# Kernel optimization log

Measured on AMD Instinct MI355X. Metric: run time of the kernel, lower is better.

## Reference

```python
"""Hybrid parallel-head-group backbone for a diffusion / flow-matching generator over latent tokens.

Four trunk layers. In each layer one RMSNorm + adaLN-modulated input feeds a single combined input
projection whose columns are split among four parallel token mixers, each a quarter of the mixing width:
  A  bidirectional chunked gated linear attention (GLA, low-rank data-dependent forget gate), 4 heads
  B  Conformer convolution module (GLU -> depthwise conv width 31 -> LayerNorm -> swish)
  C  short gated convolution (B * conv3(C * h))
  D  multi-head latent attention (low-rank q / kv, decoupled 2-D axial rotary key), 4 heads
Mixer outputs are concatenated and pass through one output projection, followed by an adaLN-gated
residual add and an adaLN-modulated SwiGLU FFN. Context tokens are an un-noised prefix using the same
weights, modulated by c_ctx, and read only context; latent tokens read context and latent.

Inputs:  x (BATCH, SEQ, D_MODEL), c (BATCH, D_MODEL), ctx (BATCH, CTX_LEN, D_MODEL), c_ctx (D_MODEL,),
         per-layer parameters stacked on a leading DEPTH axis.
Output:  latent stream (BATCH, SEQ, D_MODEL) after the final RMSNorm.
"""
import jax, jax.numpy as jnp
from jax import lax
import numpy as np

D_MODEL = 2048
BATCH = 2
SEQ = 4096
DEPTH = 4

GRID_W = 64
CTX_LEN = 256
EPS = 1e-6

D_MIX = D_MODEL
GLA_HEADS = 4
GLA_DK = 128
GLA_DV = 128
GLA_W = GLA_HEADS * GLA_DV
GLA_GATE_RANK = 16
GLA_GATE_NORM = 16.0
GLA_CHUNK = 64
CONF_W = 512
CONF_KERNEL = 31
SC_W = 512
SC_KERNEL = 3
MLA_HEADS = 4
MLA_NOPE = 128
MLA_ROPE = 64
MLA_V = 128
MLA_Q_RANK = 384
MLA_KV_RANK = 128
Q_BLOCK = 128
AXIS_DIM = MLA_ROPE // 2
ROPE_FREQS = AXIS_DIM // 2
ROPE_BASE = 10000.0
D_FF = -(-8 * D_MODEL // (3 * 256)) * 256

IN_SIZES = (GLA_HEADS * GLA_DK, GLA_HEADS * GLA_DK, GLA_W, GLA_W, GLA_GATE_RANK, GLA_GATE_RANK,
            CONF_W, CONF_W,
            SC_W, SC_W, SC_W,
            MLA_Q_RANK, MLA_KV_RANK, MLA_ROPE)
IN_W = sum(IN_SIZES)
IN_SPLITS = tuple(int(s) for s in np.cumsum(IN_SIZES)[:-1])


def rms_norm(x, g):
    xf = x.astype(jnp.float32)
    y = xf * lax.rsqrt(jnp.mean(xf * xf, axis=-1, keepdims=True) + EPS)
    return (y * g.astype(jnp.float32)).astype(x.dtype)


def layer_norm(x, g, b):
    xf = x.astype(jnp.float32)
    mu = jnp.mean(xf, axis=-1, keepdims=True)
    xc = xf - mu
    y = xc * lax.rsqrt(jnp.mean(xc * xc, axis=-1, keepdims=True) + EPS)
    return (y * g.astype(jnp.float32) + b.astype(jnp.float32)).astype(x.dtype)


def depthwise_conv(u, w):
    return lax.conv_general_dilated(u, w[:, None, :].astype(u.dtype), window_strides=(1,), padding='SAME',
                                    dimension_numbers=('NWC', 'WIO', 'NWC'),
                                    feature_group_count=u.shape[-1])


def to_heads(t, d):
    return jnp.swapaxes(t.reshape(t.shape[0], t.shape[1], -1, d), 1, 2)


def rope_tables(L):
    rows = L // GRID_W
    row = jnp.repeat(jnp.arange(rows, dtype=jnp.float32), GRID_W)
    col = jnp.tile(jnp.arange(GRID_W, dtype=jnp.float32), rows)
    inv = ROPE_BASE ** (-jnp.arange(ROPE_FREQS, dtype=jnp.float32) * 2.0 / AXIS_DIM)
    ang = jnp.stack([row[:, None] * inv, col[:, None] * inv], axis=1)
    return jnp.cos(ang), jnp.sin(ang)


def apply_rope(t, cos, sin):
    tr = t.reshape(t.shape[:-1] + (2, 2, ROPE_FREQS)).astype(jnp.float32)
    t1, t2 = tr[..., 0, :], tr[..., 1, :]
    out = jnp.stack([t1 * cos - t2 * sin, t2 * cos + t1 * sin], axis=-2)
    return out.reshape(t.shape).astype(t.dtype)


def gla_chunked(q, k, v, logd, s0):
    """Chunked gated linear attention. q,k,logd (B,H,L,DK); v (B,H,L,DV); s0 (B,H,DK,DV).
    S_t = diag(exp(logd_t)) S_{t-1} + k_t^T v_t ; o_t = q_t S_t. Returns (o, S_final)."""
    q, k, v, logd = (t.astype(jnp.float32) for t in (q, k, v, logd))
    b_, h_, L, _ = q.shape
    n = L // GLA_CHUNK

    def chunks(t):
        return jnp.moveaxis(t.reshape(b_, h_, n, GLA_CHUNK, t.shape[-1]), 2, 0)

    idx = jnp.arange(GLA_CHUNK)
    lower = (idx[:, None] >= idx[None, :])[..., None]

    def step(s, inp):
        qi, ki, vi, gi = inp
        bcum = jnp.cumsum(gi, axis=2)
        o_inter = jnp.einsum('bhcd,bhde->bhce', qi * jnp.exp(bcum), s)
        diff = bcum[:, :, :, None, :] - bcum[:, :, None, :, :]
        decay = jnp.where(lower, jnp.exp(jnp.minimum(diff, 0.0)), 0.0)
        scores = jnp.einsum('bhid,bhjd,bhijd->bhij', qi, ki, decay)
        o_intra = jnp.einsum('bhij,bhje->bhie', scores, vi)
        blast = bcum[:, :, -1:, :]
        s_new = jnp.exp(blast[:, :, 0, :])[..., None] * s + jnp.einsum(
            'bhcd,bhce->bhde', ki * jnp.exp(blast - bcum), vi)
        return s_new, o_inter + o_intra

    s_fin, oc = lax.scan(step, s0.astype(jnp.float32), (chunks(q), chunks(k), chunks(v), chunks(logd)))
    return jnp.moveaxis(oc, 0, 2).reshape(b_, h_, L, -1), s_fin


def gla_mixer(zc, zl, fg_up, fg_b, onorm_g, need_ctx):
    def prep(z):
        q, k, v, g, lr_f, lr_b = z
        q = to_heads(q, GLA_DK) * (GLA_DK ** -0.5)
        lds = [to_heads(jax.nn.log_sigmoid((lr @ fg_up[d] + fg_b[d]).astype(jnp.float32)) / GLA_GATE_NORM,
                        GLA_DK) for d, lr in enumerate((lr_f, lr_b))]
        return q, to_heads(k, GLA_DK), to_heads(v, GLA_DV), g, lds

    qc, kc, vc, gc, ldc = prep(zc)
    ql, kl, vl, gl, ldl = prep(zl)
    flip = lambda t: jnp.flip(t, axis=2)
    zero = jnp.zeros(qc.shape[:2] + (GLA_DK, GLA_DV), jnp.float32)
    oc_f, s_cf = gla_chunked(qc, kc, vc, ldc[0], zero)
    ol_f, _ = gla_chunked(ql, kl, vl, ldl[0], s_cf)
    oc_b, s_cb = gla_chunked(flip(qc), flip(kc), flip(vc), flip(ldc[1]), zero)
    ol_b, _ = gla_chunked(flip(ql), flip(kl), flip(vl), flip(ldl[1]), s_cb)

    def finish(o, g):
        o = rms_norm(o, onorm_g)
        o = jnp.swapaxes(o, 1, 2).reshape(g.shape[0], g.shape[1], GLA_W)
        return (o * jax.nn.silu(g.astype(jnp.float32))).astype(g.dtype)

    out_l = finish(ol_f + flip(ol_b), gl)
    out_c = finish(oc_f + flip(oc_b), gc) if need_ctx else None
    return out_c, out_l


def conformer_conv(a, gate, dw, dw_b, ln_g, ln_b):
    u = a * jax.nn.sigmoid(gate)
    u = depthwise_conv(u, dw) + dw_b
    return jax.nn.silu(layer_norm(u, ln_g, ln_b))


def short_conv(bg, cg, h, dw):
    return bg * depthwise_conv(cg * h, dw)


def block_attention(qn, qr, kn, kr, v):
    """qn (B,Lq,H,NOPE), qr (B,Lq,H,ROPE), kn (B,Lk,H,NOPE), kr (B,Lk,ROPE) shared over heads,
    v (B,Lk,H,V). Dense softmax swept over 128-query blocks. Returns (B,Lq,H*V)."""
    b_, lq, h_, _ = qn.shape
    nb = lq // Q_BLOCK
    scale = (MLA_NOPE + MLA_ROPE) ** -0.5

    def blk(args):
        qn_b, qr_b = args
        s = jnp.einsum('bqhd,bkhd->bhqk', qn_b, kn) + jnp.einsum('bqhr,bkr->bhqk', qr_b, kr)
        p = jax.nn.softmax(s.astype(jnp.float32) * scale, axis=-1).astype(v.dtype)
        return jnp.einsum('bhqk,bkhd->bqhd', p, v)

    split = lambda t: jnp.moveaxis(t.reshape(b_, nb, Q_BLOCK, h_, t.shape[-1]), 1, 0)
    out = lax.map(blk, (split(qn), split(qr)))
    return jnp.moveaxis(out, 0, 1).reshape(b_, lq, h_ * MLA_V)


def mla_mixer(zc, zl, q_norm_g, kv_norm_g, w_uq, w_ukv, cos, sin, need_ctx):
    def project(z):
        cq, ckv, kr = z
        b_, n = cq.shape[:2]
        q = (rms_norm(cq, q_norm_g) @ w_uq).reshape(b_, n, MLA_HEADS, MLA_NOPE + MLA_ROPE)
        kv = (rms_norm(ckv, kv_norm_g) @ w_ukv).reshape(b_, n, MLA_HEADS, MLA_NOPE + MLA_V)
        return q[..., :MLA_NOPE], q[..., MLA_NOPE:], kv[..., :MLA_NOPE], kr, kv[..., MLA_NOPE:]

    qn_c, qr_c, kn_c, kr_c, v_c = project(zc)
    qn_l, qr_l, kn_l, kr_l, v_l = project(zl)
    qr_l = apply_rope(qr_l, cos[:, None], sin[:, None])
    kr_l = apply_rope(kr_l, cos, sin)
    out_l = block_attention(qn_l, qr_l, jnp.concatenate([kn_c, kn_l], axis=1),
                            jnp.concatenate([kr_c, kr_l], axis=1), jnp.concatenate([v_c, v_l], axis=1))
    out_c = block_attention(qn_c, qr_c, kn_c, kr_c, v_c) if need_ctx else None
    return out_c, out_l


def swiglu(h, w1, w3, w2):
    return (jax.nn.silu(h @ w1) * (h @ w3)) @ w2


def trunk_layer(x, ctx, mod_l, mod_c, p, cos, sin, need_ctx):
    sh1, sc1, g1, sh2, sc2, g2 = jnp.split(mod_l[:, None, :], 6, axis=-1)
    csh1, csc1, cg1, csh2, csc2, cg2 = jnp.split(mod_c, 6, axis=-1)
    n_ctx = ctx.shape[1]
    hl = rms_norm(x, p['norm1_g']) * (1 + sc1) + sh1
    hc = rms_norm(ctx, p['norm1_g']) * (1 + csc1) + csh1
    z = jnp.concatenate([hc, hl], axis=1) @ p['w_in']
    zc = jnp.split(z[:, :n_ctx], IN_SPLITS, axis=-1)
    zl = jnp.split(z[:, n_ctx:], IN_SPLITS, axis=-1)

    gla_c, gla_l = gla_mixer(zc[0:6], zl[0:6], p['gla_fg_up'], p['gla_fg_b'], p['gla_onorm_g'], need_ctx)
    conf = lambda zz: conformer_conv(zz[6], zz[7], p['conf_dw'], p['conf_dw_b'], p['conf_ln_g'], p['conf_ln_b'])
    sconv = lambda zz: short_conv(zz[8], zz[9], zz[10], p['sc_dw'])
    mla_c, mla_l = mla_mixer(zc[11:14], zl[11:14], p['mla_q_norm_g'], p['mla_kv_norm_g'],
                             p['mla_w_uq'], p['mla_w_ukv'], cos, sin, need_ctx)

    o_l = jnp.concatenate([gla_l, conf(zl), sconv(zl), mla_l], axis=-1) @ p['w_out']
    x = x + g1 * o_l
    x = x + g2 * swiglu(rms_norm(x, p['norm2_g']) * (1 + sc2) + sh2, p['ffn_w1'], p['ffn_w3'], p['ffn_w2'])
    if need_ctx:
        o_c = jnp.concatenate([gla_c, conf(zc), sconv(zc), mla_c], axis=-1) @ p['w_out']
        ctx = ctx + cg1 * o_c
        ctx = ctx + cg2 * swiglu(rms_norm(ctx, p['norm2_g']) * (1 + csc2) + csh2,
                                 p['ffn_w1'], p['ffn_w3'], p['ffn_w2'])
    return x, ctx


def setup_inputs(seed: int = 0) -> dict:
    key = jax.random.key(seed)
    ks = iter(jax.random.split(key, 32))
    D = D_MODEL
    nrm = lambda shape, scale: jax.random.normal(next(ks), shape, jnp.float32) * scale
    gain = lambda shape: 1.0 + nrm(shape, 0.05)
    return {
        "x": nrm((BATCH, SEQ, D), 1.0),
        "c": nrm((BATCH, D), 1.0),
        "ctx": nrm((BATCH, CTX_LEN, D), 1.0),
        "c_ctx": nrm((D,), 1.0),
        "norm1_g": gain((DEPTH, D)),
        "w_mod": nrm((DEPTH, D, 6 * D), 0.5 * D ** -0.5),
        "b_mod": nrm((DEPTH, 6 * D), 0.02),
        "w_in": nrm((DEPTH, D, IN_W), D ** -0.5),
        "gla_fg_up": nrm((DEPTH, 2, GLA_GATE_RANK, GLA_HEADS * GLA_DK), GLA_GATE_RANK ** -0.5),
        "gla_fg_b": nrm((DEPTH, 2, GLA_HEADS * GLA_DK), 0.1),
        "gla_onorm_g": gain((DEPTH, GLA_DV)),
        "conf_dw": nrm((DEPTH, CONF_KERNEL, CONF_W), CONF_KERNEL ** -0.5),
        "conf_dw_b": nrm((DEPTH, CONF_W), 0.02),
        "conf_ln_g": gain((DEPTH, CONF_W)),
        "conf_ln_b": nrm((DEPTH, CONF_W), 0.02),
        "sc_dw": nrm((DEPTH, SC_KERNEL, SC_W), SC_KERNEL ** -0.5),
        "mla_q_norm_g": gain((DEPTH, MLA_Q_RANK)),
        "mla_kv_norm_g": gain((DEPTH, MLA_KV_RANK)),
        "mla_w_uq": nrm((DEPTH, MLA_Q_RANK, MLA_HEADS * (MLA_NOPE + MLA_ROPE)), MLA_Q_RANK ** -0.5),
        "mla_w_ukv": nrm((DEPTH, MLA_KV_RANK, MLA_HEADS * (MLA_NOPE + MLA_V)), MLA_KV_RANK ** -0.5),
        "w_out": nrm((DEPTH, D_MIX, D), D_MIX ** -0.5),
        "norm2_g": gain((DEPTH, D)),
        "ffn_w1": nrm((DEPTH, D, D_FF), D ** -0.5),
        "ffn_w3": nrm((DEPTH, D, D_FF), D ** -0.5),
        "ffn_w2": nrm((DEPTH, D_FF, D), D_FF ** -0.5),
        "final_norm_g": gain((D,)),
    }


def reference(x, c, ctx, c_ctx, norm1_g, w_mod, b_mod, w_in, gla_fg_up, gla_fg_b, gla_onorm_g,
              conf_dw, conf_dw_b, conf_ln_g, conf_ln_b, sc_dw, mla_q_norm_g, mla_kv_norm_g,
              mla_w_uq, mla_w_ukv, w_out, norm2_g, ffn_w1, ffn_w3, ffn_w2, final_norm_g):
    cos, sin = rope_tables(x.shape[1])
    c_act = jax.nn.silu(c)
    cc_act = jax.nn.silu(c_ctx)
    for i in range(DEPTH):
        mod_l = c_act @ w_mod[i] + b_mod[i]
        mod_c = cc_act @ w_mod[i] + b_mod[i]
        p = dict(norm1_g=norm1_g[i], w_in=w_in[i], gla_fg_up=gla_fg_up[i], gla_fg_b=gla_fg_b[i],
                 gla_onorm_g=gla_onorm_g[i], conf_dw=conf_dw[i], conf_dw_b=conf_dw_b[i],
                 conf_ln_g=conf_ln_g[i], conf_ln_b=conf_ln_b[i], sc_dw=sc_dw[i],
                 mla_q_norm_g=mla_q_norm_g[i], mla_kv_norm_g=mla_kv_norm_g[i], mla_w_uq=mla_w_uq[i],
                 mla_w_ukv=mla_w_ukv[i], w_out=w_out[i], norm2_g=norm2_g[i], ffn_w1=ffn_w1[i],
                 ffn_w3=ffn_w3[i], ffn_w2=ffn_w2[i])
        x, ctx = trunk_layer(x, ctx, mod_l, mod_c, p, cos, sin, need_ctx=(i < DEPTH - 1))
    return rms_norm(x, final_norm_g)
```

## Files before the change

### kernel.hip

```cpp
#include <hip/hip_runtime.h>
#include <cstdio>
#include <cstdint>

#ifndef MK_MULTI
#define MK_MULTI 0
#endif

#ifndef PH_MASK
#define PH_MASK 0xFFFFFFFFu
#endif
#define PHM(b) ((PH_MASK >> (b)) & 1u)
#ifndef PROBE_ID
#define PROBE_ID 0
#endif
#define PREP(id) (PROBE_ID == (id) ? 2 : 1)
#define LAS __attribute__((address_space(3)))
#define GAS __attribute__((address_space(1)))
typedef unsigned short bf16_t;
typedef short bf16x8 __attribute__((ext_vector_type(8)));
typedef short s16x4 __attribute__((ext_vector_type(4)));
typedef float f32x4 __attribute__((ext_vector_type(4)));
typedef float f32x2 __attribute__((ext_vector_type(2)));
typedef float f32x16 __attribute__((ext_vector_type(16)));
typedef unsigned u32x4 __attribute__((ext_vector_type(4)));
typedef unsigned u32x2 __attribute__((ext_vector_type(2)));

constexpr int DM = 2048, NB = 2, SEQ = 4096, CTX = 256, DEPTH = 4, DFF = 5632;
constexpr int ML = NB * SEQ, MC = NB * CTX, MT = ML + MC;
constexpr int INW = 5216, INWP = 5376;
constexpr int ZQ = 0, ZK = 512, ZV = 1024, ZG = 1536, ZLR = 2048, ZCA = 2080, ZCG = 2592, ZSB = 3104, ZSC = 3616, ZSH = 4128, ZCQ = 4640, ZCKV = 5024, ZKR = 5152;
constexpr int NUP = 1792, KUP = 512;
constexpr int NCH = 68;
constexpr float EPS = 1e-6f;

constexpr size_t al256(size_t x) { return (x + 255) / 256 * 256; }
constexpr size_t WS_CTL = 0, CTL_BYTES = 1u << 20;
constexpr size_t WS_ROPE = WS_CTL + CTL_BYTES;
constexpr size_t WS_MODP = WS_ROPE + 8192;
constexpr size_t WS_MODV = WS_MODP + al256((size_t)8 * 4 * 3 * 12288 * 4);
constexpr size_t WS_RSTAT = WS_MODV + al256((size_t)4 * 3 * 6 * 2048 * 4);
constexpr size_t WS_WIN = WS_RSTAT + al256((size_t)4 * MT * 2 * 4);
constexpr size_t WS_WOUT = WS_WIN + (size_t)4 * INWP * DM * 2;
constexpr size_t WS_W13 = WS_WOUT + (size_t)4 * DM * DM * 2;
constexpr size_t WS_W2 = WS_W13 + (size_t)4 * 2 * DFF * DM * 2;
constexpr size_t WS_WUP = WS_W2 + (size_t)4 * DM * DFF * 2;
constexpr size_t WS_XRES = WS_WUP + (size_t)4 * NUP * KUP * 2;
constexpr size_t WS_H = WS_XRES + (size_t)MT * DM * 4;
constexpr size_t WS_Z = WS_H + (size_t)MT * DM * 2;
constexpr size_t WS_QKV = WS_Z + (size_t)MT * INWP * 2;
constexpr size_t WS_MIX = WS_QKV + (size_t)MT * NUP * 2;
constexpr size_t WS_U = WS_MIX + (size_t)MT * DM * 2;
constexpr size_t WS_GU = WS_U + (size_t)MT * DFF * 2;
constexpr size_t WS_GD = WS_GU + (size_t)16 * NCH * 16384 * 4;
constexpr size_t WS_GS = WS_GD + (size_t)16 * NCH * 128 * 4;
constexpr size_t WS_OP = WS_GS + (size_t)16 * NCH * 16384 * 2;
constexpr size_t WS_LSE = WS_OP + (size_t)2 * ML * 512 * 4;
constexpr size_t WS_END = WS_LSE + (size_t)2 * ML * 4 * 4;

constexpr int LDS_MAIN = 131072, LDS_MISC = LDS_MAIN, LDS_BYTES = LDS_MAIN + 1024;

__device__ __forceinline__ unsigned cvt_pk_bf16(float lo, float hi) { unsigned r; asm volatile("v_cvt_pk_bf16_f32 %0, %1, %2" : "=v"(r) : "v"(lo), "v"(hi)); return r; }
__device__ __forceinline__ float bf2f(unsigned short b) { return __uint_as_float(((unsigned)b) << 16); }
__device__ __forceinline__ float bflo(unsigned w) { return __uint_as_float(w << 16); }
__device__ __forceinline__ float bfhi(unsigned w) { return __uint_as_float(w & 0xffff0000u); }
__device__ __forceinline__ unsigned short f2bf(float f) { return (unsigned short)(cvt_pk_bf16(f, 0.f) & 0xffffu); }
__device__ __forceinline__ float wave_sum(float v) {
#pragma unroll
    for (int o = 1; o < 64; o <<= 1) v += __shfl_xor(v, o);
    return v;
}
__device__ __forceinline__ float sigmoidf_(float x) { return 1.0f / (1.0f + __expf(-x)); }
__device__ __forceinline__ float siluf_(float x) { return x / (1.0f + __expf(-x)); }
__device__ __forceinline__ float dot4(const f32x4& v) { return (v[0] * v[0] + v[1] * v[1]) + (v[2] * v[2] + v[3] * v[3]); }
#define LDS_WAIT() asm volatile("s_waitcnt lgkmcnt(0)" ::: "memory")
#define VM_WAIT() asm volatile("s_waitcnt vmcnt(0)" ::: "memory")

namespace pg8 {
#define PG8_LAS __attribute__((address_space(3)))
constexpr int BM = 256, BK = 64, HALF = 128, HTB = HALF * BK * 2, STAGE_BYTES = 8 * HTB, NXCD = 8, WGM = 8;
__host__ __device__ __forceinline__ int lds_byte(int r, int c) { const int st = (r >> 4) * 2 + (c >> 5), rr = r & 15, cc = c & 31, ob = rr * 64 + cc * 2; return st * 1024 + (ob ^ (((ob >> 9) & 1) << 5)); }
__host__ __device__ __forceinline__ void stage_rc(int b, int& R, int& C) { const int st = b / 1024, sb = b % 1024, swz = sb ^ (((sb >> 9) & 1) << 5); R = (st >> 1) * 16 + swz / 64; C = (st & 1) * 32 + (swz % 64) / 2; }
__host__ __device__ __forceinline__ int perm32(int rho) { const int n = rho >> 4, i = rho & 15; return 8 * (i >> 2) + 4 * n + (i & 3); }
struct Unit { int pm, pn, ks; };
struct Gemm { const bf16_t* A; const bf16_t* Bt; int M, N, K, lda, ldb; };
struct StaticOrder {
    int nM, nN, nwg, G, c;
    __host__ __device__ void init(int M, int N, int G_, int c_) { nM = M / BM; nN = N / BM; nwg = nM * nN; G = G_; c = c_; }
    __host__ __device__ bool next(int i, Unit& u) const {
        const long L = (long)i * G + c; if (L >= nwg) return false;
        int wgid = (int)L; { const int q = nwg / NXCD, r = nwg % NXCD, xcd = wgid % NXCD, off = wgid / NXCD; wgid = (xcd < r ? xcd * (q + 1) : r * (q + 1) + (xcd - r) * q) + off; }
        const int nig = WGM * nN, gid = wgid / nig, fm = gid * WGM, gsz = (nM - fm) < WGM ? (nM - fm) : WGM;
        u.pm = fm + ((wgid % nig) % gsz); u.pn = (wgid % nig) / gsz; u.ks = 0; return true;
    }
    __device__ __forceinline__ void a_ready(const Unit&) const {}
    __device__ __forceinline__ void done(const Unit&) const {}
};
template <class Epi, class Sched, bool ALIGN_EPI = true, bool SP2 = true>
__device__ __forceinline__ void gemm_phase(PG8_LAS unsigned char* lds, const Gemm g, const Sched& S, const Epi& E, const int tid) {
    const int wid = __builtin_amdgcn_readfirstlane(tid >> 6), lane = tid & 63, wr = wid >> 2, wc = wid & 3, fr = lane & 15, fq = lane >> 4;
    const int K = g.K, nt = K / BK;
    unsigned voffA[2], voffB[2];
#pragma unroll
    for (int i = 0; i < 2; ++i) { int R, C; stage_rc(tid * 16 + i * 8192, R, C); const int Rb = Epi::PERM ? ((R & ~31) + perm32(R & 31)) : R;
        voffA[i] = (unsigned)(R * g.lda + C) * 2u; voffB[i] = (unsigned)(Rb * g.ldb + C) * 2u; }
    const size_t kstep = (size_t)(BK * 2);
    const size_t hstepA = (size_t)HALF * g.lda * 2, hstepB = (size_t)HALF * g.ldb * 2;
    const size_t tstepA = 2 * hstepA, tstepB = 2 * hstepB;
    const unsigned ldsw = (unsigned)wid * 1024u;
    const int aoff = lds_byte(wr * 64 + fr, fq * 8), boff = lds_byte(wc * 32 + fr, fq * 8);
#define PG8_SA(b, h) (((b) * 2 + (h)) * HTB)
#define PG8_SB(b, h) ((4 + (b) * 2 + (h)) * HTB)
#define PG8_STAGE(bufoff, gbase, voff) do { _Pragma("unroll") for (int _i = 0; _i < 2; ++_i) \
        __builtin_amdgcn_global_load_lds((const unsigned*)((const char*)(gbase) + (voff)[_i]), (PG8_LAS unsigned*)(lds + (bufoff) + ldsw + _i * 8192), 16, 0, 0); } while (0)
#define PG8_LDA(dst, b, h) do { _Pragma("unroll") for (int m = 0; m < 4; ++m) _Pragma("unroll") for (int k = 0; k < 2; ++k) dst[m][k] = *(const PG8_LAS bf16x8*)(lds + PG8_SA(b, h) + aoff + m * 2048 + k * 1024); } while (0)
#define PG8_LDB(dst, b, h) do { _Pragma("unroll") for (int n = 0; n < 2; ++n) _Pragma("unroll") for (int k = 0; k < 2; ++k) dst[n][k] = *(const PG8_LAS bf16x8*)(lds + PG8_SB(b, h) + boff + n * 2048 + k * 1024); } while (0)
#define PG8_MMA(ai, bj, At, Bt) do { __builtin_amdgcn_s_setprio(1); _Pragma("unroll") for (int m = 0; m < 4; ++m) _Pragma("unroll") for (int n = 0; n < 2; ++n) _Pragma("unroll") for (int k = 0; k < 2; ++k) \
        acc[ai][bj][m][n] = __builtin_amdgcn_mfma_f32_16x16x32_bf16(Bt[n][k], At[m][k], acc[ai][bj][m][n], 0, 0, 0); __builtin_amdgcn_s_setprio(0); } while (0)
#define PG8_WAIT_V(n) asm volatile("s_waitcnt vmcnt(" #n ")" ::: "memory")
#define PG8_WAIT_L(n) asm volatile("s_waitcnt lgkmcnt(" #n ")" ::: "memory")
#define PG8_BAR __builtin_amdgcn_s_barrier()
#define PG8_SCHED __builtin_amdgcn_sched_barrier(0)
    Unit cur, nxt; int ui = 0;
    if (!S.next(0, cur)) return;
    f32x4 acc[2][2][4][2];
#pragma unroll
    for (int a = 0; a < 2; ++a)
#pragma unroll
        for (int b = 0; b < 2; ++b)
#pragma unroll
            for (int m = 0; m < 4; ++m)
#pragma unroll
                for (int n = 0; n < 2; ++n) acc[a][b][m][n] = (f32x4){0.f, 0.f, 0.f, 0.f};
    bf16x8 At[4][2], B0[2][2], B1[2][2];
    const size_t kspan = (size_t)K * 2;
    const char* cA = (const char*)g.A + (size_t)cur.pm * tstepA + (size_t)cur.ks * kspan; const char* cB = (const char*)g.Bt + (size_t)cur.pn * tstepB + (size_t)cur.ks * kspan;
    S.a_ready(cur);
    if constexpr (SP2) {
        PG8_STAGE(PG8_SB(0, 0), cB, voffB); PG8_STAGE(PG8_SB(0, 1), cB + hstepB, voffB); PG8_STAGE(PG8_SA(0, 0), cA, voffA); PG8_STAGE(PG8_SA(0, 1), cA + hstepA, voffA);
        if (wr == 1) PG8_BAR;
        PG8_WAIT_V(2); PG8_BAR;
        PG8_STAGE(PG8_SB(1, 0), cB + kstep, voffB); PG8_STAGE(PG8_SA(1, 0), cA + kstep, voffA); PG8_STAGE(PG8_SB(1, 1), cB + hstepB + kstep, voffB);
        PG8_WAIT_V(6); PG8_BAR;
    } else {
        PG8_STAGE(PG8_SB(0, 0), cB, voffB); PG8_STAGE(PG8_SA(0, 0), cA, voffA); PG8_STAGE(PG8_SB(0, 1), cB + hstepB, voffB); PG8_STAGE(PG8_SA(0, 1), cA + hstepA, voffA);
        if (wr == 1) PG8_BAR;
        PG8_WAIT_V(4); PG8_BAR;
        PG8_STAGE(PG8_SB(1, 0), cB + kstep, voffB); PG8_STAGE(PG8_SA(1, 0), cA + kstep, voffA); PG8_STAGE(PG8_SB(1, 1), cB + hstepB + kstep, voffB);
        PG8_WAIT_V(6); PG8_BAR;
    }
    for (;;) {
        const bool has_next = S.next(ui + 1, nxt);
        const char* nA = has_next ? (const char*)g.A + (size_t)nxt.pm * tstepA + (size_t)nxt.ks * kspan : cA; const char* nB = has_next ? (const char*)g.Bt + (size_t)nxt.pn * tstepB + (size_t)nxt.ks * kspan : cB;
        for (int t = 0; t < nt; t += 2) {
            const bool last = (t == nt - 2);
            const char* a1 = cA + (size_t)(t + 1) * kstep;
            const char* a2 = last ? nA : cA + (size_t)(t + 2) * kstep; const char* b2 = last ? nB : cB + (size_t)(t + 2) * kstep;
            const char* a3 = a2 + kstep; const char* b3 = b2 + kstep;
            if (last && has_next) S.a_ready(nxt);
            if constexpr (SP2) {
            PG8_LDB(B0, 0, 0); PG8_LDB(B1, 0, 1); PG8_SCHED; PG8_LDA(At, 0, 0); PG8_STAGE(PG8_SA(1, 1), a1 + hstepA, voffA);
            PG8_WAIT_V(8); PG8_WAIT_L(0); PG8_BAR; PG8_MMA(0, 0, At, B0); PG8_MMA(0, 1, At, B1); PG8_BAR; PG8_SCHED;
            PG8_LDA(At, 0, 1); PG8_STAGE(PG8_SB(0, 0), b2, voffB); PG8_STAGE(PG8_SB(0, 1), b2 + hstepB, voffB); PG8_STAGE(PG8_SA(0, 0), a2, voffA);
            PG8_WAIT_V(8); PG8_WAIT_L(0); PG8_BAR; PG8_MMA(1, 0, At, B0); PG8_MMA(1, 1, At, B1); PG8_BAR; PG8_SCHED;
            PG8_LDB(B0, 1, 0); PG8_LDB(B1, 1, 1); PG8_SCHED; PG8_LDA(At, 1, 0); PG8_STAGE(PG8_SA(0, 1), a2 + hstepA, voffA);
            PG8_WAIT_V(8); PG8_WAIT_L(0); PG8_BAR; PG8_MMA(0, 0, At, B0); PG8_MMA(0, 1, At, B1); PG8_BAR; PG8_SCHED;
            PG8_LDA(At, 1, 1); PG8_STAGE(PG8_SB(1, 0), b3, voffB); PG8_STAGE(PG8_SB(1, 1), b3 + hstepB, voffB); PG8_STAGE(PG8_SA(1, 0), a3, voffA);
            PG8_WAIT_V(8); PG8_WAIT_L(0); PG8_BAR; PG8_MMA(1, 0, At, B0); PG8_MMA(1, 1, At, B1); PG8_BAR; PG8_SCHED;
            } else {
            PG8_LDB(B0, 0, 0); PG8_SCHED; PG8_LDA(At, 0, 0); PG8_STAGE(PG8_SA(1, 1), a1 + hstepA, voffA);
            PG8_WAIT_L(8); PG8_BAR; PG8_WAIT_L(0); PG8_MMA(0, 0, At, B0); PG8_BAR; PG8_SCHED;
            PG8_LDB(B1, 0, 1); PG8_STAGE(PG8_SB(0, 0), b2, voffB);
            PG8_BAR; PG8_WAIT_L(0); PG8_MMA(0, 1, At, B1); PG8_BAR;
            PG8_LDA(At, 0, 1); PG8_STAGE(PG8_SA(0, 0), a2, voffA);
            PG8_BAR; PG8_WAIT_L(0); PG8_MMA(1, 0, At, B0); PG8_BAR; PG8_SCHED;
            PG8_STAGE(PG8_SB(0, 1), b2 + hstepB, voffB);
            PG8_WAIT_V(6); PG8_BAR; PG8_MMA(1, 1, At, B1); PG8_BAR;
            PG8_LDB(B0, 1, 0); PG8_SCHED; PG8_LDA(At, 1, 0); PG8_STAGE(PG8_SA(0, 1), a2 + hstepA, voffA);
            PG8_WAIT_L(8); PG8_BAR; PG8_WAIT_L(0); PG8_MMA(0, 0, At, B0); PG8_BAR; PG8_SCHED;
            PG8_LDB(B1, 1, 1); PG8_STAGE(PG8_SB(1, 0), b3, voffB);
            PG8_BAR; PG8_WAIT_L(0); PG8_MMA(0, 1, At, B1); PG8_BAR;
            PG8_LDA(At, 1, 1); PG8_STAGE(PG8_SA(1, 0), a3, voffA);
            PG8_BAR; PG8_WAIT_L(0); PG8_MMA(1, 0, At, B0); PG8_BAR; PG8_SCHED;
            PG8_STAGE(PG8_SB(1, 1), b3 + hstepB, voffB);
            PG8_WAIT_V(6); PG8_BAR; PG8_MMA(1, 1, At, B1); PG8_BAR;
            }
        }
        if constexpr (ALIGN_EPI) { if (wr == 0) PG8_BAR; }
        E(acc, cur, wr, wc, fr, fq);
        if (!has_next) break;
#pragma unroll
        for (int a = 0; a < 2; ++a)
#pragma unroll
            for (int b = 0; b < 2; ++b)
#pragma unroll
                for (int m = 0; m < 4; ++m)
#pragma unroll
                    for (int n = 0; n < 2; ++n) acc[a][b][m][n] = (f32x4){0.f, 0.f, 0.f, 0.f};
        cur = nxt; cA = nA; cB = nB; ++ui;
        if constexpr (ALIGN_EPI) { if (wr == 1) PG8_BAR; }
    }
    PG8_WAIT_V(0);
    if constexpr (!ALIGN_EPI) { if (wr == 0) PG8_BAR; }
    PG8_BAR;
#undef PG8_SA
#undef PG8_SB
#undef PG8_STAGE
#undef PG8_LDA
#undef PG8_LDB
#undef PG8_MMA
#undef PG8_WAIT_V
#undef PG8_WAIT_L
#undef PG8_BAR
#undef PG8_SCHED
}

struct SplitKOrder {
    int nunits, G, c;
    __host__ __device__ void init(int nsplit, int G_, int c_) { nunits = 16 * nsplit; G = G_; c = c_; }
    __host__ __device__ bool next(int i, Unit& u) const { const int L = i * G + c; if (L >= nunits) return false; u.pm = L & 1; const int rest = L >> 1; u.pn = rest & 7; u.ks = rest >> 3; return true; }
    __device__ __forceinline__ void a_ready(const Unit&) const {}
    __device__ __forceinline__ void done(const Unit&) const {}
};
__device__ __forceinline__ void rope8(f32x4& v0, f32x4& v1, const f32x2* cs) {
    const f32x2 c0 = cs[0], c1 = cs[1], c2 = cs[2], c3 = cs[3];
    float a, b;
    a = v0[0]; b = v0[1]; v0[0] = a * c0.x - b * c0.y; v0[1] = b * c0.x + a * c0.y;
    a = v0[2]; b = v0[3]; v0[2] = a * c1.x - b * c1.y; v0[3] = b * c1.x + a * c1.y;
    a = v1[0]; b = v1[1]; v1[0] = a * c2.x - b * c2.y; v1[1] = b * c2.x + a * c2.y;
    a = v1[2]; b = v1[3]; v1[2] = a * c3.x - b * c3.y; v1[3] = b * c3.x + a * c3.y;
}

struct EpiIn {
    static constexpr bool PERM = true;
    bf16_t* Z; float* rstat; const f32x2* rope;
    __device__ __forceinline__ void operator()(const f32x4 (&acc)[2][2][4][2], const Unit& u, int wr, int wc, int fr, int fq) const {
        const int row0 = u.pm * BM + wr * 64 + fr; const int colw0 = u.pn * BM + wc * 32;
        const bool special = (u.pn >= 18);
#pragma unroll
        for (int ai = 0; ai < 2; ++ai)
#pragma unroll
            for (int m = 0; m < 4; ++m) {
                const int row = row0 + ai * HALF + m * 16;
                bf16_t* rowp = Z + (size_t)row * INWP + colw0 + 8 * fq;
                float sq = 0.f, skv = 0.f;
#pragma unroll
                for (int bj = 0; bj < 2; ++bj) {
                    f32x4 v0 = acc[ai][bj][m][0], v1 = acc[ai][bj][m][1];
                    if (special) {
                        const int colw = colw0 + bj * HALF;
                        if (colw >= ZCQ && colw < ZCKV) sq += dot4(v0) + dot4(v1);
                        else if (colw >= ZCKV && colw < ZKR) skv += dot4(v0) + dot4(v1);
                        else if (colw >= ZKR && colw < INW && u.pm < 32) {
                            const int axis = (colw - ZKR) >> 5, t = row & (SEQ - 1), pos = axis ? (t & 63) : (t >> 6);
                            rope8(v0, v1, rope + pos * 16 + 4 * fq);
                        }
                    }
                    u32x4 w; w.x = cvt_pk_bf16(v0[0], v0[1]); w.y = cvt_pk_bf16(v0[2], v0[3]); w.z = cvt_pk_bf16(v1[0], v1[1]); w.w = cvt_pk_bf16(v1[2], v1[3]);
                    *(u32x4*)(rowp + bj * HALF) = w;
                }
                if (special) {
                    sq += __shfl_xor(sq, 16); sq += __shfl_xor(sq, 32); skv += __shfl_xor(skv, 16); skv += __shfl_xor(skv, 32);
                    if (fq == 0) { if (sq != 0.f) atomicAdd(rstat + (size_t)row * 2, sq); if (skv != 0.f) atomicAdd(rstat + (size_t)row * 2 + 1, skv); }
                }
            }
    }
};
struct EpiUp {
    static constexpr bool PERM = true;
    bf16_t* O; const float* rstat; const f32x2* rope;
    __device__ __forceinline__ void operator()(const f32x4 (&acc)[2][2][4][2], const Unit& u, int wr, int wc, int fr, int fq) const {
        const int row0 = u.pm * BM + wr * 64 + fr; const int colw0 = u.pn * BM + wc * 32;
#pragma unroll
        for (int ai = 0; ai < 2; ++ai)
#pragma unroll
            for (int m = 0; m < 4; ++m) {
                const int row = row0 + ai * HALF + m * 16;
                const f32x2 ss = *(const f32x2*)(rstat + (size_t)row * 2);
                const float rq = rsqrtf(ss.x * (1.0f / 384.0f) + EPS), rkv = rsqrtf(ss.y * (1.0f / 128.0f) + EPS);
                bf16_t* rowp = O + (size_t)row * NUP + colw0 + 8 * fq;
#pragma unroll
                for (int bj = 0; bj < 2; ++bj) {
                    const int colw = colw0 + bj * HALF;
                    const float sc = colw < 768 ? rq : rkv;
                    f32x4 v0 = acc[ai][bj][m][0] * sc, v1 = acc[ai][bj][m][1] * sc;
                    if (colw < 768 && u.pm < 32) {
                        const int within = colw % 192;
                        if (within >= 128) { const int axis = (within - 128) >> 5, t = row & (SEQ - 1), pos = axis ? (t & 63) : (t >> 6); rope8(v0, v1, rope + pos * 16 + 4 * fq); }
                    }
                    u32x4 w; w.x = cvt_pk_bf16(v0[0], v0[1]); w.y = cvt_pk_bf16(v0[2], v0[3]); w.z = cvt_pk_bf16(v1[0], v1[1]); w.w = cvt_pk_bf16(v1[2], v1[3]);
                    *(u32x4*)(rowp + bj * HALF) = w;
                }
            }
    }
};
struct EpiRes {
    static constexpr bool PERM = false;
    const float* base_lat; const float* base_ctx; float* out; const float* gate;
    __device__ __forceinline__ void operator()(const f32x4 (&acc)[2][2][4][2], const Unit& u, int wr, int wc, int fr, int fq) const {
        const int row0 = u.pm * BM + wr * 64 + fr, col0 = u.pn * BM + wc * 32 + 4 * fq;
        const int r = u.pm < 16 ? 0 : (u.pm < 32 ? 1 : 2);
        const float* gp = gate + (size_t)r * 6 * DM + col0;
        f32x4 gv[2][2];
#pragma unroll
        for (int bj = 0; bj < 2; ++bj)
#pragma unroll
            for (int n = 0; n < 2; ++n) gv[bj][n] = *(const f32x4*)(gp + bj * HALF + n * 16);
#pragma unroll
        for (int ai = 0; ai < 2; ++ai)
#pragma unroll
            for (int m = 0; m < 4; ++m) {
                const int row = row0 + ai * HALF + m * 16;
                const float* bp = (u.pm < 32 ? base_lat + (size_t)row * DM : base_ctx + (size_t)(row - ML) * DM) + col0;
                float* op = out + (size_t)row * DM + col0;
#pragma unroll
                for (int bj = 0; bj < 2; ++bj)
#pragma unroll
                    for (int n = 0; n < 2; ++n) { const f32x4 b = *(const f32x4*)(bp + bj * HALF + n * 16); *(f32x4*)(op + bj * HALF + n * 16) = b + gv[bj][n] * acc[ai][bj][m][n]; }
            }
    }
};
struct EpiSlab {
    static constexpr bool PERM = false;
    float* slab;
    __device__ __forceinline__ void operator()(const f32x4 (&acc)[2][2][4][2], const Unit& u, int wr, int wc, int fr, int fq) const {
        const int row0 = u.pm * BM + wr * 64 + fr, col0 = u.pn * BM + wc * 32 + 4 * fq;
#pragma unroll
        for (int ai = 0; ai < 2; ++ai)
#pragma unroll
            for (int m = 0; m < 4; ++m) { float* op = slab + ((size_t)u.ks * MC + row0 + ai * HALF + m * 16) * DM + col0;
#pragma unroll
                for (int bj = 0; bj < 2; ++bj)
#pragma unroll
                    for (int n = 0; n < 2; ++n) *(f32x4*)(op + bj * HALF + n * 16) = acc[ai][bj][m][n]; }
    }
};
struct EpiSwiglu {
    static constexpr bool PERM = true;
    bf16_t* U;
    __device__ __forceinline__ void operator()(const f32x4 (&acc)[2][2][4][2], const Unit& u, int wr, int wc, int fr, int fq) const {
        const int row0 = u.pm * BM + wr * 64 + fr, oc = u.pn * HALF + wc * 32 + 8 * fq;
#pragma unroll
        for (int ai = 0; ai < 2; ++ai)
#pragma unroll
            for (int m = 0; m < 4; ++m) {
                const int row = row0 + ai * HALF + m * 16;
                float o[8];
#pragma unroll
                for (int n = 0; n < 2; ++n)
#pragma unroll
                    for (int j = 0; j < 4; ++j) { const float a = acc[ai][0][m][n][j], b = acc[ai][1][m][n][j]; o[n * 4 + j] = a * b * __builtin_amdgcn_rcpf(1.0f + __builtin_amdgcn_exp2f(-1.4426950408889634f * a)); }
                u32x4 w; w.x = cvt_pk_bf16(o[0], o[1]); w.y = cvt_pk_bf16(o[2], o[3]); w.z = cvt_pk_bf16(o[4], o[5]); w.w = cvt_pk_bf16(o[6], o[7]);
                *(u32x4*)(U + (size_t)row * DFF + oc) = w;
            }
    }
};
}

#define XB_TMO      128
#define XB_XCNT(j)  (256  + 64 * (j))
#define XB_XSUB(j)  (1280 + 64 * (j))
#define XB_XGEN(j)  (2304 + 64 * (j))
#define XB_TOP      3328
#define XB_TOPGEN   3392
#define XCD_BAR_WORDS 3456
#define XB_SPIN_CAP (1u << 18)
__device__ __forceinline__ unsigned xb_ld(unsigned* p)              { return __hip_atomic_load(p, __ATOMIC_RELAXED, __HIP_MEMORY_SCOPE_AGENT); }
__device__ __forceinline__ unsigned xb_add(unsigned* p, unsigned v) { return __hip_atomic_fetch_add(p, v, __ATOMIC_RELAXED, __HIP_MEMORY_SCOPE_AGENT); }
__device__ __forceinline__ unsigned xb_xcc_id() { return (unsigned)__builtin_amdgcn_s_getreg((3 << 11) | 20) & 0xFu; }
#define XB_SPIN(cond, bar) do { unsigned _sp = 0; while (cond) { __builtin_amdgcn_s_sleep(1); \
    if ((++_sp & 255u) == 0u) { if (xb_ld(&(bar)[XB_TMO])) break; if (_sp > XB_SPIN_CAP) { atomicAdd(&(bar)[XB_TMO], 1u); break; } } } } while (0)
struct XcdBarrier { unsigned* bar; unsigned x; volatile LAS unsigned* st; };
__device__ __forceinline__ XcdBarrier xcd_barrier_post(unsigned* bar, volatile LAS unsigned* st) {
    XcdBarrier b; b.bar = bar; b.x = xb_xcc_id(); b.st = st;
    if (threadIdx.x == 0) (void)xb_add(&bar[XB_XCNT(b.x)], 1u);
    return b;
}
__device__ __forceinline__ void xcd_barrier_complete(unsigned* bar, unsigned x, unsigned& nloc, unsigned& nx) {
    const unsigned G = gridDim.x * gridDim.y * gridDim.z;
    unsigned sum, cnt, mine, sp = 0u;
    for (;;) {
        sum = 0u; cnt = 0u; mine = 0u;
#pragma unroll
        for (unsigned j = 0; j < 16; ++j) { const unsigned c = xb_ld(&bar[XB_XCNT(j)]); sum += c; cnt += (c > 0u) ? 1u : 0u; mine = (j == x) ? c : mine; }
        if (sum == G) break;
        __builtin_amdgcn_s_sleep(1);
        if ((++sp & 255u) == 0u) { if (xb_ld(&bar[XB_TMO])) break; if (sp > XB_SPIN_CAP) { atomicAdd(&bar[XB_TMO], 1u); break; } }
    }
    nloc = mine > 0u ? mine : 1u; nx = cnt > 0u ? cnt : 1u;
}
__device__ __forceinline__ void xcd_barrier(const XcdBarrier& b) {
    asm volatile("s_waitcnt vmcnt(0)" ::: "memory");
    __syncthreads();
    if (threadIdx.x == 0) {
        unsigned* bar = b.bar;
        __builtin_amdgcn_s_waitcnt(0);
        unsigned nloc = b.st[0], nx = b.st[1];
        if (nloc == 0u) { xcd_barrier_complete(bar, b.x, nloc, nx); b.st[0] = nloc; b.st[1] = nx; }
        const unsigned old = xb_add(&bar[XB_XSUB(b.x)], 1u);
        const unsigned gen = old / nloc;
        if (old + 1u == (gen + 1u) * nloc) {
            __builtin_amdgcn_fence(__ATOMIC_RELEASE, "agent");
            asm volatile("s_waitcnt vmcnt(0)" ::: "memory");
            const unsigned og = xb_add(&bar[XB_TOP], 1u);
            const unsigned tg = og / nx;
            if (og + 1u == (tg + 1u) * nx) xb_add(&bar[XB_TOPGEN], 1u);
            else XB_SPIN(xb_ld(&bar[XB_TOPGEN]) == tg, bar);
            __builtin_amdgcn_fence(__ATOMIC_ACQUIRE, "agent");
            xb_add(&bar[XB_XGEN(b.x)], 1u);
            asm volatile("s_waitcnt vmcnt(0)" ::: "memory");
        } else {
            XB_SPIN(xb_ld(&bar[XB_XGEN(b.x)]) == gen, bar);
            __builtin_amdgcn_fence(__ATOMIC_ACQUIRE, "agent");
            asm volatile("s_waitcnt vmcnt(0)" ::: "memory");
        }
    }
    __syncthreads();
}

struct Params {
    const float *x, *c, *ctx, *c_ctx, *norm1_g, *w_mod, *b_mod, *w_in, *fg_up, *fg_b, *onorm_g, *conf_dw, *conf_dw_b, *conf_ln_g, *conf_ln_b, *sc_dw,
                *qn_g, *kvn_g, *w_uq, *w_ukv, *w_out, *norm2_g, *w1, *w3, *w2, *final_g;
    float* out; unsigned char* ws; int ph_lo, ph_hi;
};

template <class RowMap>
__device__ __forceinline__ void transpose_item64(const float* W, int N, bf16_t* WT, int ldk, int kofs, const RowMap& rm, const float* gain, LAS unsigned* scr, int item, int lane) {
    const int nblk = (N + 63) >> 6, kb = item / nblk, nb = item % nblk, k0 = 64 * kb, n0 = 64 * nb;
    const bool nvalid = (n0 + lane) < N;
    const float* src = W + (size_t)k0 * N + n0 + (nvalid ? lane : 0);
    float v[64];
#pragma unroll
    for (int kk = 0; kk < 64; ++kk) v[kk] = src[(size_t)kk * N];
    if (gain) {
#pragma unroll
        for (int kk = 0; kk < 64; ++kk) v[kk] *= gain[k0 + kk];
    }
#pragma unroll
    for (int j = 0; j < 32; ++j) scr[lane * 33 + j] = cvt_pk_bf16(v[2 * j], v[2 * j + 1]);
    LDS_WAIT(); asm volatile("" ::: "memory");
    const int c = lane & 7;
#pragma unroll
    for (int j = 0; j < 8; ++j) { const int n = (lane >> 3) + 8 * j;
        if (n0 + n < N) { const LAS unsigned* q = scr + n * 33 + 4 * c; u32x4 o; o.x = q[0]; o.y = q[1]; o.z = q[2]; o.w = q[3];
            *(u32x4*)(WT + (size_t)rm(n0 + n) * ldk + kofs + k0 + 8 * c) = o; } }
    LDS_WAIT(); asm volatile("" ::: "memory");
}
struct RmId { __device__ __forceinline__ int operator()(int n) const { return n; } };
struct RmIn { __device__ __forceinline__ int operator()(int n) const { if (n < ZKR) return n; const int rc = n - ZKR, a = rc >> 5, hf = (rc >> 4) & 1, i = rc & 15; return ZKR + a * 32 + 2 * i + hf; } };
struct RmUq { __device__ __forceinline__ int operator()(int n) const { const int hd = n / 192, within = n % 192; if (within < 128) return n; const int rc = within - 128, a = rc >> 5, hf = (rc >> 4) & 1, i = rc & 15; return hd * 192 + 128 + a * 32 + 2 * i + hf; } };
struct RmOff { int off; __device__ __forceinline__ int operator()(int n) const { return off + n; } };
struct RmFf { int off; __device__ __forceinline__ int operator()(int n) const { return (n >> 7) * 256 + off + (n & 127); } };

struct Frame {
    LAS unsigned char* lds; int tid, lane, wave, G, bid; unsigned char* ws; const Params* p;
};

__device__ __forceinline__ void phase_p0a(const Params& P, LAS unsigned char* lds, int tid, int lane, int wave, int G, int bid) {
    unsigned char* ws = P.ws;
    const int gw = bid * 8 + wave, NGW = G * 8;
    const int gt = bid * 512 + tid, NGT = G * 512;
    LAS float* act = (LAS float*)(lds + 8 * 8448);
    for (int i = tid; i < 3 * DM; i += 512) { const int r = i / DM, k = i % DM; const float v = r < 2 ? P.c[r * DM + k] : P.c_ctx[k]; act[i] = v / (1.0f + expf(-v)); }
    __syncthreads();
    {
        float* modp = (float*)(ws + WS_MODP);
        for (int it = gw; it < 4 * 48 * 8; it += NGW) {
            const int layer = it / 384, rem = it % 384, cb = rem / 8, ks = rem % 8;
            const int col0 = cb * 256 + lane * 4;
            const float* Wp = P.w_mod + ((size_t)layer * DM + (size_t)ks * 256) * 12288 + col0;
            const LAS float* a0 = act + ks * 256;
            f32x4 s0 = {0.f, 0.f, 0.f, 0.f}, s1 = s0, s2 = s0;
#pragma unroll 16
            for (int k = 0; k < 256; ++k) { const f32x4 w = *(const f32x4*)(Wp + (size_t)k * 12288); s0 += w * a0[k]; s1 += w * a0[DM + k]; s2 += w * a0[2 * DM + k]; }
            float* o = modp + (((size_t)ks * 4 + layer) * 3) * 12288 + col0;
            *(f32x4*)(o) = s0; *(f32x4*)(o + 12288) = s1; *(f32x4*)(o + 2 * 12288) = s2;
        }
    }
    {
        LAS unsigned* scr = (LAS unsigned*)(lds + wave * 8448);
        constexpr int I_IN = (DM / 64) * ((INW + 63) / 64), I_OUT = (DM / 64) * (DM / 64), I_FF = (DM / 64) * (DFF / 64), I_W2 = (DFF / 64) * (DM / 64), I_UQ = (384 / 64) * (768 / 64), I_UKV = (128 / 64) * (1024 / 64);
        constexpr int PER_LAYER = I_IN + I_OUT + 2 * I_FF + I_W2 + I_UQ + I_UKV;
        for (int it = gw; it < 4 * PER_LAYER; it += NGW) {
            const int layer = it / PER_LAYER; int r = it % PER_LAYER;
            if (r < I_IN) { transpose_item64(P.w_in + (size_t)layer * DM * INW, INW, (bf16_t*)(ws + WS_WIN) + (size_t)layer * INWP * DM, DM, 0, RmIn{}, nullptr, scr, r, lane); continue; } r -= I_IN;
            if (r < I_OUT) { transpose_item64(P.w_out + (size_t)layer * DM * DM, DM, (bf16_t*)(ws + WS_WOUT) + (size_t)layer * DM * DM, DM, 0, RmId{}, nullptr, scr, r, lane); continue; } r -= I_OUT;
            if (r < I_FF) { transpose_item64(P.w1 + (size_t)layer * DM * DFF, DFF, (bf16_t*)(ws + WS_W13) + (size_t)layer * 2 * DFF * DM, DM, 0, RmFf{0}, nullptr, scr, r, lane); continue; } r -= I_FF;
            if (r < I_FF) { transpose_item64(P.w3 + (size_t)layer * DM * DFF, DFF, (bf16_t*)(ws + WS_W13) + (size_t)layer * 2 * DFF * DM, DM, 0, RmFf{128}, nullptr, scr, r, lane); continue; } r -= I_FF;
            if (r < I_W2) { transpose_item64(P.w2 + (size_t)layer * DFF * DM, DM, (bf16_t*)(ws + WS_W2) + (size_t)layer * DM * DFF, DFF, 0, RmId{}, nullptr, scr, r, lane); continue; } r -= I_W2;
            if (r < I_UQ) { transpose_item64(P.w_uq + (size_t)layer * 384 * 768, 768, (bf16_t*)(ws + WS_WUP) + (size_t)layer * NUP * KUP, KUP, 0, RmUq{}, P.qn_g + layer * 384, scr, r, lane); continue; } r -= I_UQ;
            transpose_item64(P.w_ukv + (size_t)layer * 128 * 1024, 1024, (bf16_t*)(ws + WS_WUP) + (size_t)layer * NUP * KUP, KUP, 384, RmOff{768}, P.kvn_g + layer * 128, scr, r, lane);
        }
    }
    {
        constexpr int PADW = (INWP - INW) * DM / 8;
        for (int i = gt; i < 4 * PADW; i += NGT) { const int layer = i / PADW, j = i % PADW;
            *(u32x4*)((bf16_t*)(ws + WS_WIN) + ((size_t)layer * INWP + INW) * DM + (size_t)j * 8) = (u32x4){0u, 0u, 0u, 0u}; }
        constexpr int ZQ_ = 768 * 16, ZKV_ = 1024 * 48;
        for (int i = gt; i < 4 * (ZQ_ + ZKV_); i += NGT) { const int layer = i / (ZQ_ + ZKV_), j = i % (ZQ_ + ZKV_);
            bf16_t* WU = (bf16_t*)(ws + WS_WUP) + (size_t)layer * NUP * KUP;
            if (j < ZQ_) *(u32x4*)(WU + (size_t)(j >> 4) * KUP + 384 + (j & 15) * 8) = (u32x4){0u, 0u, 0u, 0u};
            else { const int jj = j - ZQ_; *(u32x4*)(WU + (size_t)(768 + jj / 48) * KUP + (jj % 48) * 8) = (u32x4){0u, 0u, 0u, 0u}; } }
    }
    {
        f32x2* rope = (f32x2*)(ws + WS_ROPE);
        for (int i = gt; i < 1024; i += NGT) { const int pos = i >> 4, f = i & 15; const float inv = powf(10000.0f, -(float)f * 2.0f / 32.0f); const float ang = (float)pos * inv; rope[i] = (f32x2){cosf(ang), sinf(ang)}; }
        float* rs = (float*)(ws + WS_RSTAT);
        for (int i = gt; i < 4 * MT * 2; i += NGT) rs[i] = 0.f;
    }
}
__device__ __forceinline__ void phase_p0b(const Params& P, int tid, int G, int bid) {
    const float* modp = (const float*)(P.ws + WS_MODP); float* modv = (float*)(P.ws + WS_MODV);
    for (int i = bid * 512 + tid; i < 4 * 3 * 12288; i += G * 512) {
        const int layer = i / (3 * 12288), rem = i % (3 * 12288), r = rem / 12288, c12 = rem % 12288, j = c12 / DM, col = c12 % DM;
        float s = P.b_mod[layer * 12288 + c12];
#pragma unroll
        for (int ks = 0; ks < 8; ++ks) s += modp[(((size_t)ks * 4 + layer) * 3 + r) * 12288 + c12];
        if (j == 1) s = P.norm1_g[layer * DM + col] * (1.0f + s);
        if (j == 4) s = P.norm2_g[layer * DM + col] * (1.0f + s);
        modv[(((size_t)layer * 3 + r) * 6 + j) * DM + col] = s;
    }
}

__device__ __forceinline__ void phase_norm(LAS unsigned char* lds, const float* xlat, const float* xctx, const float* modl  , int jg, int jsh, bf16_t* H, bool with_ctx,
                                           const float* slab, int nslab, const float* sgate, float* xctx_out, int tid, int lane, int wave, int G, int bid) {
    if (with_ctx) {
        LAS float* red = (LAS float*)lds;
        const float* gp = modl + ((size_t)2 * 6 + jg) * DM; const float* sp = modl + ((size_t)2 * 6 + jsh) * DM;
        for (int r0 = bid * 2; r0 < MC; r0 += G * 2) {
            const int col = wave * 256 + lane * 4;
            f32x4 v[2]; float ss[2];
#pragma unroll
            for (int q = 0; q < 2; ++q) { const int row = r0 + q;
                v[q] = *(const f32x4*)(xctx + (size_t)row * DM + col);
                if (nslab > 0) { f32x4 a = {0.f, 0.f, 0.f, 0.f};
                    for (int sI = 0; sI < nslab; ++sI) a += *(const f32x4*)(slab + ((size_t)sI * MC + row) * DM + col);
                    v[q] += *(const f32x4*)(sgate + col) * a;
                    *(f32x4*)(xctx_out + (size_t)row * DM + col) = v[q]; }
                ss[q] = wave_sum(dot4(v[q])); }
            if (lane == 0) { red[wave * 2] = ss[0]; red[wave * 2 + 1] = ss[1]; }
            __syncthreads();
            const f32x4 gs = *(const f32x4*)(gp + col), sh = *(const f32x4*)(sp + col);
#pragma unroll
            for (int q = 0; q < 2; ++q) { float t = 0.f;
#pragma unroll
                for (int w = 0; w < 8; ++w) t += red[w * 2 + q];
                const float rstd = rsqrtf(t * (1.0f / DM) + EPS);
                const f32x4 o = v[q] * rstd * gs + sh; u32x2 w2; w2.x = cvt_pk_bf16(o[0], o[1]); w2.y = cvt_pk_bf16(o[2], o[3]);
                *(u32x2*)(H + (size_t)(ML + r0 + q) * DM + col) = w2; }
            __syncthreads();
        }
    }
    const int rpw = (ML + G - 1) / G;
    int cur = -1; f32x4 gsv[8], shv[8];
    for (int k = wave; k < rpw; k += 8) {
        const int row = bid * rpw + k; if (row >= ML) break;
        const int r = row < SEQ ? 0 : 1;
        if (r != cur) { cur = r; const float* gp = modl + ((size_t)r * 6 + jg) * DM; const float* sp = modl + ((size_t)r * 6 + jsh) * DM;
#pragma unroll
            for (int j = 0; j < 8; ++j) { gsv[j] = *(const f32x4*)(gp + (lane + 64 * j) * 4); shv[j] = *(const f32x4*)(sp + (lane + 64 * j) * 4); } }
        const float* xr = xlat + (size_t)row * DM;
        f32x4 v[8]; float ss = 0.f;
#pragma unroll
        for (int j = 0; j < 8; ++j) { v[j] = *(const f32x4*)(xr + (lane + 64 * j) * 4); ss += dot4(v[j]); }
        const float rstd = rsqrtf(wave_sum(ss) * (1.0f / DM) + EPS);
        bf16_t* hr = H + (size_t)row * DM;
#pragma unroll
        for (int j = 0; j < 8; ++j) { const f32x4 o = v[j] * rstd * gsv[j] + shv[j]; u32x2 w; w.x = cvt_pk_bf16(o[0], o[1]); w.y = cvt_pk_bf16(o[2], o[3]); *(u32x2*)(hr + (lane + 64 * j) * 4) = w; }
    }
}
__device__ __forceinline__ void phase_final(const float* X, const float* g, float* out, int lane, int wave, int G, int bid) {
    for (int row = bid * 8 + wave; row < ML; row += G * 8) {
        const float* xr = X + (size_t)row * DM; f32x4 v[8]; float ss = 0.f;
#pragma unroll
        for (int j = 0; j < 8; ++j) { v[j] = *(const f32x4*)(xr + (lane + 64 * j) * 4); ss += dot4(v[j]); }
        const float rstd = rsqrtf(wave_sum(ss) * (1.0f / DM) + EPS);
#pragma unroll
        for (int j = 0; j < 8; ++j) { const f32x4 gg = *(const f32x4*)(g + (lane + 64 * j) * 4); *(f32x4*)(out + (size_t)row * DM + (lane + 64 * j) * 4) = v[j] * rstd * gg; }
    }
}

constexpr int GL_RQ = 0;
constexpr int GL_RK = 16384;
constexpr int GL_RV = 32768;
constexpr int GL_QT = 49152;
constexpr int GL_KT = 66560;
constexpr int GL_PP = 83968;
constexpr int GL_VT = 93184;
constexpr int GL_LR = 111616;
constexpr int GL_TOT = 119808;
__device__ __forceinline__ int gla_row0(int b, int id) { return id < 4 ? ML + b * CTX + id * 64 : b * SEQ + (id - 4) * 64; }
template <bool WITH_Q>
__device__ __forceinline__ void gla_stage(LAS unsigned char* lds, const bf16_t* Z, int row0, int h, int tid) {
    const int t = tid >> 3, dg = (tid & 7) * 16;
    const bf16_t* zr = Z + (size_t)(row0 + t) * INWP + h * 128 + dg;
    const u32x4 k0 = *(const u32x4*)(zr + ZK), k1 = *(const u32x4*)(zr + ZK + 8), v0 = *(const u32x4*)(zr + ZV), v1 = *(const u32x4*)(zr + ZV + 8);
    u32x4 q0 = {0u, 0u, 0u, 0u}, q1 = q0; if (WITH_Q) { q0 = *(const u32x4*)(zr + ZQ); q1 = *(const u32x4*)(zr + ZQ + 8); }
    u32x4 l0 = {0u, 0u, 0u, 0u}, l1 = l0;
    if (tid < 128) { const bf16_t* lp = Z + (size_t)(row0 + (tid >> 1)) * INWP + ZLR + (tid & 1) * 8; l0 = *(const u32x4*)lp; l1 = *(const u32x4*)(lp + 16); }
    *(LAS u32x4*)(lds + GL_RK + t * 256 + dg * 2) = k0; *(LAS u32x4*)(lds + GL_RK + t * 256 + dg * 2 + 16) = k1;
    *(LAS u32x4*)(lds + GL_RV + t * 256 + dg * 2) = v0; *(LAS u32x4*)(lds + GL_RV + t * 256 + dg * 2 + 16) = v1;
    if (WITH_Q) { *(LAS u32x4*)(lds + GL_RQ + t * 256 + dg * 2) = q0; *(LAS u32x4*)(lds + GL_RQ + t * 256 + dg * 2 + 16) = q1; }
    if (tid < 128) { LAS float* LR = (LAS float*)(lds + GL_LR) + (tid >> 1) * 16 + (tid & 1) * 8;
        LR[0] = bflo(l0.x); LR[1] = bfhi(l0.x); LR[2] = bflo(l0.y); LR[3] = bfhi(l0.y); LR[4] = bflo(l0.z); LR[5] = bfhi(l0.z); LR[6] = bflo(l0.w); LR[7] = bfhi(l0.w);
        LAS float* L1 = LR + 1024;
        L1[0] = bflo(l1.x); L1[1] = bfhi(l1.x); L1[2] = bflo(l1.y); L1[3] = bfhi(l1.y); L1[4] = bflo(l1.z); L1[5] = bfhi(l1.z); L1[6] = bflo(l1.w); L1[7] = bfhi(l1.w); }
}
__device__ __forceinline__ void gla_decay_local(LAS unsigned char* lds, const float* fgup  , const float* fgb  , int h, int dir, int tid, float (&p)[16]) {
    const int d = tid & 127, seg = tid >> 7;
    float fg[16];
#pragma unroll
    for (int r = 0; r < 16; ++r) fg[r] = fgup[r * 512 + h * 128 + d];
    const float fb = fgb[h * 128 + d];
    const LAS float* LR = (const LAS float*)(lds + GL_LR) + dir * 1024 + seg * 256;
#pragma unroll
    for (int i = 0; i < 16; ++i) { float x = fb;
#pragma unroll
        for (int r4 = 0; r4 < 4; ++r4) { const f32x4 l = *(const LAS f32x4*)(LR + i * 16 + r4 * 4); x += l[0] * fg[r4 * 4] + l[1] * fg[r4 * 4 + 1] + l[2] * fg[r4 * 4 + 2] + l[3] * fg[r4 * 4 + 3]; }
        p[i] = (fminf(x, 0.f) - __logf(1.0f + __expf(-fabsf(x)))) * (1.0f / 16.0f); }
    if (dir == 0) {
#pragma unroll
        for (int i = 1; i < 16; ++i) p[i] += p[i - 1];
        ((LAS float*)(lds + GL_TOT))[seg * 128 + d] = p[15];
    } else {
#pragma unroll
        for (int i = 14; i >= 0; --i) p[i] += p[i + 1];
        ((LAS float*)(lds + GL_TOT))[seg * 128 + d] = p[0];
    }
}
__device__ __forceinline__ float gla_offsets(const LAS unsigned char* lds, int dir, int tid, float (&p)[16]) {
    const int d = tid & 127, seg = tid >> 7;
    const LAS float* T = (const LAS float*)(lds + GL_TOT) + d;
    const float t0 = T[0], t1 = T[128], t2 = T[256], t3 = T[384];
    float off;
    if (dir == 0) off = (seg > 0 ? t0 : 0.f) + (seg > 1 ? t1 : 0.f) + (seg > 2 ? t2 : 0.f);
    else off = (seg < 3 ? t3 : 0.f) + (seg < 2 ? t2 : 0.f) + (seg < 1 ? t1 : 0.f);
#pragma unroll
    for (int i = 0; i < 16; ++i) p[i] += off;
    return (t0 + t1) + (t2 + t3);
}
__device__ __forceinline__ void gla_build_vT(LAS unsigned char* lds, int tid) {
    const int e = tid & 127, seg = tid >> 7;
    const LAS bf16_t* RV = (const LAS bf16_t*)(lds + GL_RV) + (16 * seg) * 128 + e;
    unsigned w[8];
#pragma unroll
    for (int i = 0; i < 8; ++i) w[i] = (unsigned)RV[(2 * i) * 128] | ((unsigned)RV[(2 * i + 1) * 128] << 16);
    LAS u32x4* dst = (LAS u32x4*)(lds + GL_VT + e * 144 + seg * 32);
    dst[0] = (u32x4){w[0], w[1], w[2], w[3]}; dst[1] = (u32x4){w[4], w[5], w[6], w[7]};
}
__device__ __forceinline__ void gla_g1_item(LAS unsigned char* lds, const Params& P, int layer, int item, int tid, int lane, int wave) {
    const bf16_t* Z = (const bf16_t*)(P.ws + WS_Z);
    const int id = item % NCH, h = (item / NCH) & 3, b = item / (4 * NCH);
    const int row0 = gla_row0(b, id);
    gla_stage<false>(lds, Z, row0, h, tid);
    __syncthreads();
    LAS bf16_t* KH = (LAS bf16_t*)(lds + GL_QT);
    const LAS bf16_t* VT = (const LAS bf16_t*)(lds + GL_VT);
    const int d = tid & 127, seg = tid >> 7;
    for (int dir = 0; dir < 2; ++dir) {
        const int seq = (b * 4 + h) * 2 + dir;
        float p[16];
        gla_decay_local(lds, P.fg_up + ((size_t)layer * 2 + dir) * 16 * 512, P.fg_b + ((size_t)layer * 2 + dir) * 512, h, dir, tid, p);
        __syncthreads();
        const float blast = gla_offsets(lds, dir, tid, p);
        {
            const LAS bf16_t* RK = (const LAS bf16_t*)(lds + GL_RK) + (16 * seg) * 128 + d;
            unsigned w[8];
#pragma unroll
            for (int i = 0; i < 8; ++i) w[i] = cvt_pk_bf16(bf2f(RK[(2 * i) * 128]) * __expf(blast - p[2 * i]), bf2f(RK[(2 * i + 1) * 128]) * __expf(blast - p[2 * i + 1]));
            LAS u32x4* dst = (LAS u32x4*)(lds + GL_QT + d * 144 + seg * 32);
            dst[0] = (u32x4){w[0], w[1], w[2], w[3]}; dst[1] = (u32x4){w[4], w[5], w[6], w[7]};
            if (dir == 0) gla_build_vT(lds, tid);
            if (seg == 0) ((float*)(P.ws + WS_GD))[((size_t)seq * NCH + id) * 128 + d] = __expf(blast);
        }
        __syncthreads();
        {
            const int eb = wave >> 1, r32 = lane & 31, hi = lane >> 5;
            float* U = (float*)(P.ws + WS_GU) + ((size_t)seq * NCH + id) * 16384;
#pragma unroll
            for (int q = 0; q < 2; ++q) { const int db = 2 * (wave & 1) + q; f32x16 acc = {};
#pragma unroll
                for (int kk = 0; kk < 4; ++kk) { const bf16x8 av = *(const LAS bf16x8*)(VT + (32 * eb + r32) * 72 + 16 * kk + 8 * hi), bv = *(const LAS bf16x8*)(KH + (32 * db + r32) * 72 + 16 * kk + 8 * hi);
                    acc = __builtin_amdgcn_mfma_f32_32x32x16_bf16(av, bv, acc, 0, 0, 0); }
#pragma unroll
                for (int r = 0; r < 16; ++r) { const int e = 32 * eb + (r & 3) + 8 * (r >> 2) + 4 * hi; U[e * 128 + 32 * db + r32] = acc[r]; } }
        }
        __syncthreads();
    }
}
__device__ __forceinline__ void gla_g2(const Params& P, int tid, int G, int bid) {
    const float* U = (const float*)(P.ws + WS_GU); const float* Dv = (const float*)(P.ws + WS_GD); bf16_t* S = (bf16_t*)(P.ws + WS_GS);
    for (int slot = bid * 512 + tid; slot < 16 * 8192; slot += G * 512) {
        const int seq = slot >> 13, el = (slot & 8191) * 2, d = el & 127, dir = seq & 1;
        float s0 = 0.f, s1 = 0.f;
#pragma unroll 4
        for (int p = 0; p < NCH; ++p) {
            const int id = dir == 0 ? p : (p < 4 ? 3 - p : 71 - p);
            const size_t base = ((size_t)seq * NCH + id);
            *(unsigned*)(S + base * 16384 + el) = cvt_pk_bf16(s0, s1);
            const f32x2 u = *(const f32x2*)(U + base * 16384 + el), dd = *(const f32x2*)(Dv + base * 128 + d);
            s0 = dd.x * s0 + u.x; s1 = dd.y * s1 + u.y;
        }
    }
}
__device__ __forceinline__ void gla_g3_item(LAS unsigned char* lds, const Params& P, int layer, int item, int tid, int lane, int wave) {
    const bf16_t* Z = (const bf16_t*)(P.ws + WS_Z);
    const int id = item % NCH, h = (item / NCH) & 3, b = item / (4 * NCH);
    const int row0 = gla_row0(b, id);
    const int r32 = lane & 31, hi = lane >> 5, rb = wave >> 2, cb = wave & 3;
    const int d = tid & 127, seg = tid >> 7;
    const u32x4* gsrc = (const u32x4*)(Z + (size_t)(row0 + (tid >> 3)) * INWP + ZG + h * 128 + (tid & 7) * 16); const u32x4 ga = gsrc[0], gb = gsrc[1];
    gla_stage<true>(lds, Z, row0, h, tid);
    __syncthreads();
    LAS bf16_t* QT = (LAS bf16_t*)(lds + GL_QT); LAS bf16_t* KT = (LAS bf16_t*)(lds + GL_KT); LAS bf16_t* PP = (LAS bf16_t*)(lds + GL_PP);
    const LAS bf16_t* VT = (const LAS bf16_t*)(lds + GL_VT);
    f32x16 o = {};
    for (int dir = 0; dir < 2; ++dir) {
        const int seq = (b * 4 + h) * 2 + dir;
        const bf16_t* Sg = (const bf16_t*)(P.ws + WS_GS) + ((size_t)seq * NCH + id) * 16384 + (size_t)(32 * cb + r32) * 128 + 8 * hi;
        bf16x8 sf[8];
#pragma unroll
        for (int kk = 0; kk < 8; ++kk) sf[kk] = *(const bf16x8*)(Sg + 16 * kk);
        float p[16];
        gla_decay_local(lds, P.fg_up + ((size_t)layer * 2 + dir) * 16 * 512, P.fg_b + ((size_t)layer * 2 + dir) * 512, h, dir, tid, p);
        __syncthreads();
        (void)gla_offsets(lds, dir, tid, p);
        {
            const LAS bf16_t* RQ = (const LAS bf16_t*)(lds + GL_RQ) + (16 * seg) * 128 + d; const LAS bf16_t* RK = (const LAS bf16_t*)(lds + GL_RK) + (16 * seg) * 128 + d;
#pragma unroll
            for (int i = 0; i < 16; ++i) { const int t = 16 * seg + i;
                QT[t * 136 + d] = f2bf(bf2f(RQ[i * 128]) * (0.08838834764831845f * __expf(p[i])));
                KT[t * 136 + d] = f2bf(bf2f(RK[i * 128]) * __expf(fminf(-p[i], 80.f))); }
            if (dir == 0) gla_build_vT(lds, tid);
        }
        __syncthreads();
        {
            const int bi = wave >> 1, fr = lane & 15, fq = lane >> 4;
#pragma unroll
            for (int q = 0; q < 2; ++q) { const int bj = 2 * (wave & 1) + q; f32x4 acc = {0.f, 0.f, 0.f, 0.f};
#pragma unroll
                for (int kk = 0; kk < 4; ++kk) { const bf16x8 av = *(const LAS bf16x8*)(QT + (16 * bi + fr) * 136 + 32 * kk + 8 * fq), bv = *(const LAS bf16x8*)(KT + (16 * bj + fr) * 136 + 32 * kk + 8 * fq);
                    acc = __builtin_amdgcn_mfma_f32_16x16x32_bf16(av, bv, acc, 0, 0, 0); }
                const int jt = 16 * bj + fr;
#pragma unroll
                for (int r = 0; r < 4; ++r) { const int it = 16 * bi + 4 * fq + r; const bool keep = dir == 0 ? (jt <= it) : (jt >= it); PP[it * 72 + jt] = f2bf(keep ? acc[r] : 0.f); } }
        }
        __syncthreads();
        {
#pragma unroll
            for (int kk = 0; kk < 4; ++kk) { const bf16x8 av = *(const LAS bf16x8*)(PP + (32 * rb + r32) * 72 + 16 * kk + 8 * hi), bv = *(const LAS bf16x8*)(VT + (32 * cb + r32) * 72 + 16 * kk + 8 * hi);
                o = __builtin_amdgcn_mfma_f32_32x32x16_bf16(av, bv, o, 0, 0, 0); }
#pragma unroll
            for (int kk = 0; kk < 8; ++kk) { const bf16x8 av = *(const LAS bf16x8*)(QT + (32 * rb + r32) * 136 + 16 * kk + 8 * hi);
                o = __builtin_amdgcn_mfma_f32_32x32x16_bf16(av, sf[kk], o, 0, 0, 0); }
        }
        __syncthreads();
    }
    LAS float* OS = (LAS float*)(lds + GL_RQ);
#pragma unroll
    for (int r = 0; r < 16; ++r) { const int t = 32 * rb + (r & 3) + 8 * (r >> 2) + 4 * hi; OS[t * 132 + 32 * cb + r32] = o[r]; }
    __syncthreads();
    {
        const int t = tid >> 3, eg = (tid & 7) * 16;
        f32x4 v[4]; float ss = 0.f;
#pragma unroll
        for (int q = 0; q < 4; ++q) { v[q] = *(const LAS f32x4*)(OS + t * 132 + eg + 4 * q); ss += dot4(v[q]); }
        ss += __shfl_xor(ss, 1); ss += __shfl_xor(ss, 2); ss += __shfl_xor(ss, 4);
        const float rstd = rsqrtf(ss * (1.0f / 128.0f) + EPS);
        const unsigned gw[8] = {ga.x, ga.y, ga.z, ga.w, gb.x, gb.y, gb.z, gb.w};
        const float* og = P.onorm_g + layer * 128 + eg;
        unsigned ow[8];
#pragma unroll
        for (int i = 0; i < 8; ++i) { const float g0 = bflo(gw[i]), g1 = bfhi(gw[i]);
            const float o0 = v[i >> 1][(i & 1) * 2] * rstd * og[2 * i] * siluf_(g0), o1 = v[i >> 1][(i & 1) * 2 + 1] * rstd * og[2 * i + 1] * siluf_(g1);
            ow[i] = cvt_pk_bf16(o0, o1); }
        bf16_t* mp = (bf16_t*)(P.ws + WS_MIX) + (size_t)(row0 + t) * DM + h * 128 + eg;
        *(u32x4*)(mp) = (u32x4){ow[0], ow[1], ow[2], ow[3]}; *(u32x4*)(mp + 8) = (u32x4){ow[4], ow[5], ow[6], ow[7]};
    }
    __syncthreads();
}

__device__ __forceinline__ void conf_item(LAS unsigned char* lds, const Params& P, int layer, int item, int tid, int lane, int wave) {
    const bf16_t* Z = (const bf16_t*)(P.ws + WS_Z);
    const int r0 = item * 16;
    const int s0 = r0 < ML ? (r0 & ~(SEQ - 1)) : ML + ((r0 - ML) & ~(CTX - 1)), s1 = s0 + (r0 < ML ? SEQ : CTX);
    LAS float* UB = (LAS float*)lds;
    LAS float* YB = (LAS float*)(lds + 46 * 512 * 4);
    const int c = tid;
    u32x4 av[6], gv[6];
#pragma unroll
    for (int i = 0; i < 6; ++i) { const int pc = tid + 512 * i, rr = pc >> 6, ch = pc & 63, row = r0 - 15 + rr;
        const bool ok = (pc < 46 * 64) && row >= s0 && row < s1; const bf16_t* zp = Z + (size_t)(ok ? row : s0) * INWP + ch * 8;
        av[i] = *(const u32x4*)(zp + ZCA); gv[i] = *(const u32x4*)(zp + ZCG);
        if (!ok) { av[i] = (u32x4){0u, 0u, 0u, 0u}; } }
    float w[31];
#pragma unroll
    for (int j = 0; j < 31; ++j) w[j] = P.conf_dw[((size_t)layer * 31 + j) * 512 + c];
    const float bias = P.conf_dw_b[layer * 512 + c];
#pragma unroll
    for (int i = 0; i < 6; ++i) { const int pc = tid + 512 * i, rr = pc >> 6, ch = pc & 63;
        if (pc < 46 * 64) { const unsigned aw[4] = {av[i].x, av[i].y, av[i].z, av[i].w}, gw[4] = {gv[i].x, gv[i].y, gv[i].z, gv[i].w};
            f32x4 u0, u1;
            u0[0] = bflo(aw[0]) * sigmoidf_(bflo(gw[0])); u0[1] = bfhi(aw[0]) * sigmoidf_(bfhi(gw[0])); u0[2] = bflo(aw[1]) * sigmoidf_(bflo(gw[1])); u0[3] = bfhi(aw[1]) * sigmoidf_(bfhi(gw[1]));
            u1[0] = bflo(aw[2]) * sigmoidf_(bflo(gw[2])); u1[1] = bfhi(aw[2]) * sigmoidf_(bfhi(gw[2])); u1[2] = bflo(aw[3]) * sigmoidf_(bflo(gw[3])); u1[3] = bfhi(aw[3]) * sigmoidf_(bfhi(gw[3]));
            *(LAS f32x4*)(UB + rr * 512 + ch * 8) = u0; *(LAS f32x4*)(UB + rr * 512 + ch * 8 + 4) = u1; } }
    __syncthreads();
#pragma unroll
    for (int g8 = 0; g8 < 2; ++g8) {
        float win[38];
#pragma unroll
        for (int i = 0; i < 38; ++i) win[i] = UB[(g8 * 8 + i) * 512 + c];
#pragma unroll
        for (int r = 0; r < 8; ++r) { float y = bias;
#pragma unroll
            for (int j = 0; j < 31; ++j) y += w[j] * win[r + j];
            YB[(g8 * 8 + r) * 512 + c] = y; }
    }
    __syncthreads();
    {
        const float* lg = P.conf_ln_g + layer * 512 + 8 * lane; const float* lb = P.conf_ln_b + layer * 512 + 8 * lane;
        const f32x4 g0 = *(const f32x4*)lg, g1 = *(const f32x4*)(lg + 4), b0 = *(const f32x4*)lb, b1 = *(const f32x4*)(lb + 4);
#pragma unroll
        for (int q = 0; q < 2; ++q) { const int t = 2 * wave + q;
            f32x4 y0 = *(const LAS f32x4*)(YB + t * 512 + 8 * lane), y1 = *(const LAS f32x4*)(YB + t * 512 + 8 * lane + 4);
            const float mean = wave_sum((y0[0] + y0[1]) + (y0[2] + y0[3]) + (y1[0] + y1[1]) + (y1[2] + y1[3])) * (1.0f / 512.0f);
            y0 = y0 - mean; y1 = y1 - mean;
            const float rstd = rsqrtf(wave_sum(dot4(y0) + dot4(y1)) * (1.0f / 512.0f) + EPS);
            y0 = y0 * rstd * g0 + b0; y1 = y1 * rstd * g1 + b1;
            u32x4 o; o.x = cvt_pk_bf16(siluf_(y0[0]), siluf_(y0[1])); o.y = cvt_pk_bf16(siluf_(y0[2]), siluf_(y0[3])); o.z = cvt_pk_bf16(siluf_(y1[0]), siluf_(y1[1])); o.w = cvt_pk_bf16(siluf_(y1[2]), siluf_(y1[3]));
            *(u32x4*)((bf16_t*)(P.ws + WS_MIX) + (size_t)(r0 + t) * DM + 512 + 8 * lane) = o; }
    }
    __syncthreads();
}
__device__ __forceinline__ void sconv_item(const Params& P, int layer, int item, int tid) {
    const bf16_t* Z = (const bf16_t*)(P.ws + WS_Z);
    const int row = item * 16 + (tid >> 5);
    const int s0 = row < ML ? (row & ~(SEQ - 1)) : ML + ((row - ML) & ~(CTX - 1)), s1 = s0 + (row < ML ? SEQ : CTX);
#pragma unroll
    for (int q = 0; q < 2; ++q) {
        const int c0 = ((tid & 31) + 32 * q) * 8;
        float acc[8];
#pragma unroll
        for (int i = 0; i < 8; ++i) acc[i] = 0.f;
#pragma unroll
        for (int j = 0; j < 3; ++j) { const int rr = row + j - 1;
            if (rr >= s0 && rr < s1) { const u32x4 cg = *(const u32x4*)(Z + (size_t)rr * INWP + ZSC + c0), hh = *(const u32x4*)(Z + (size_t)rr * INWP + ZSH + c0);
                const float* wp = P.sc_dw + ((size_t)layer * 3 + j) * 512 + c0; const f32x4 w0 = *(const f32x4*)wp, w1 = *(const f32x4*)(wp + 4);
                const unsigned cw[4] = {cg.x, cg.y, cg.z, cg.w}, hw[4] = {hh.x, hh.y, hh.z, hh.w};
#pragma unroll
                for (int i = 0; i < 4; ++i) { const float wa = i < 2 ? w0[2 * i] : w1[2 * i - 4], wb = i < 2 ? w0[2 * i + 1] : w1[2 * i - 3];
                    acc[2 * i] += wa * bflo(cw[i]) * bflo(hw[i]); acc[2 * i + 1] += wb * bfhi(cw[i]) * bfhi(hw[i]); } } }
        const u32x4 bg = *(const u32x4*)(Z + (size_t)row * INWP + ZSB + c0); const unsigned bw[4] = {bg.x, bg.y, bg.z, bg.w};
        u32x4 o; unsigned ow[4];
#pragma unroll
        for (int i = 0; i < 4; ++i) ow[i] = cvt_pk_bf16(bflo(bw[i]) * acc[2 * i], bfhi(bw[i]) * acc[2 * i + 1]);
        o.x = ow[0]; o.y = ow[1]; o.z = ow[2]; o.w = ow[3];
        *(u32x4*)((bf16_t*)(P.ws + WS_MIX) + (size_t)row * DM + 1024 + c0) = o;
    }
}

namespace att {
constexpr int NW = 8, QBLK = 32, KVBLK = 64;
constexpr float SCALE = 0.07216878364870322f;
constexpr float THR = 8.f;
constexpr int SHM_V = KVBLK * 128 * 2, SHM_K = KVBLK * 192 * 2;
constexpr int OFF_K = 2 * SHM_V, OFF_WS = OFF_K + 2 * SHM_K, OFF_QR = OFF_WS + 2048;
#define KSWZ(row, colB) ((row) * 384 + ((colB) ^ ((((row) >> 1) & 7) << 4)))
#define SBAR() __builtin_amdgcn_sched_barrier(0)
__device__ __forceinline__ int crow(int r, int hi) { return (r & 3) + 8 * (r >> 2) + 4 * hi; }
__device__ __forceinline__ void partialSM(f32x16& p0, f32x16& p1, float& m_reg, float& mn, float& alpha) {
    constexpr float C = SCALE * 1.4426950408889634f;
    float pmax = p0[0];
#pragma unroll
    for (int r = 1; r < 16; ++r) pmax = fmaxf(pmax, p0[r]);
#pragma unroll
    for (int r = 0; r < 16; ++r) pmax = fmaxf(pmax, p1[r]);
    { auto rr = __builtin_amdgcn_permlane32_swap(__float_as_uint(pmax), __float_as_uint(pmax), false, false);
      pmax = fmaxf(__uint_as_float(rr[0]), __uint_as_float(rr[1])); }
    if (__builtin_expect(__all(pmax - m_reg <= THR / SCALE), 1)) { mn = m_reg; alpha = 1.f; }
    else { mn = fmaxf(m_reg, pmax); alpha = __builtin_amdgcn_exp2f((m_reg - mn) * C); m_reg = mn; }
    const float mnC = -mn * C;
#pragma unroll
    for (int r = 0; r < 16; ++r) p0[r] = fmaf(p0[r], C, mnC);
#pragma unroll
    for (int r = 0; r < 16; ++r) p1[r] = fmaf(p1[r], C, mnC);
#pragma unroll
    for (int r = 0; r < 16; ++r) p0[r] = __builtin_amdgcn_exp2f(p0[r]);
}
__device__ __forceinline__ void finishSM(f32x16& p0, f32x16& p1, float alpha, float& l_reg, bf16x8& pa0, bf16x8& pa1, bf16x8& pa2, bf16x8& pa3) {
#pragma unroll
    for (int r = 0; r < 16; ++r) p1[r] = __builtin_amdgcn_exp2f(p1[r]);
    float ps = 0;
#pragma unroll
    for (int r = 0; r < 16; ++r) ps += p0[r];
#pragma unroll
    for (int r = 0; r < 16; ++r) ps += p1[r];
    { auto rr = __builtin_amdgcn_permlane32_swap(__float_as_uint(ps), __float_as_uint(ps), false, false);
      ps = __uint_as_float(rr[0]) + __uint_as_float(rr[1]); }
    l_reg = l_reg * alpha + ps;
#define PK4(Pv, BASE, OUT) do { unsigned a0 = cvt_pk_bf16(Pv[BASE + 0], Pv[BASE + 1]), a1 = cvt_pk_bf16(Pv[BASE + 2], Pv[BASE + 3]);   \
    unsigned b0 = cvt_pk_bf16(Pv[BASE + 4], Pv[BASE + 5]), b1 = cvt_pk_bf16(Pv[BASE + 6], Pv[BASE + 7]);                              \
    auto r0 = __builtin_amdgcn_permlane32_swap(a0, b0, false, false); auto r1 = __builtin_amdgcn_permlane32_swap(a1, b1, false, false); \
    u32x4 w = {r0[0], r1[0], r0[1], r1[1]}; OUT = *reinterpret_cast<bf16x8*>(&w); } while (0)
    PK4(p0, 0, pa0); PK4(p0, 8, pa1); PK4(p1, 0, pa2); PK4(p1, 8, pa3);
#undef PK4
}
__device__ __forceinline__ void qkt(f32x16& p0, f32x16& p1, const LAS unsigned char* Ks, const bf16x8* qr, const LAS unsigned char* qrp, int qsw, const int (&kq)[4], int hi) {
    p0 = f32x16{}; p1 = f32x16{};
#pragma unroll
    for (int d0 = 0; d0 < 12; ++d0) {
        const bf16x8 b0 = *(const LAS bf16x8*)(Ks + kq[d0 & 3] + 128 * (d0 >> 2));
        const bf16x8 b1 = *(const LAS bf16x8*)(Ks + kq[d0 & 3] + 128 * (d0 >> 2) + 32 * 384);
        bf16x8 qv; if (d0 < 8) qv = qr[d0]; else qv = *(const LAS bf16x8*)(qrp + (((2 * (d0 - 8) + hi) ^ qsw) << 4));
        p0 = __builtin_amdgcn_mfma_f32_32x32x16_bf16(b0, qv, p0, 0, 0, 0);
        p1 = __builtin_amdgcn_mfma_f32_32x32x16_bf16(b1, qv, p1, 0, 0, 0); }
}
__device__ __forceinline__ int v_st(int k, int c) { const int kk = (k & ~0xC) | ((k & 4) << 1) | ((k & 8) >> 1); return ((kk >> 3) * 4 + (c >> 5)) * 512 + ((kk & 7) * 32 + (c & 31)) * 2; }
__device__ __forceinline__ int v_rd_base(int lane) { return ((lane & 3) << 3) | (((lane >> 2) & 3) << 6) | (((lane >> 4) & 1) << 5) | (((lane >> 5) & 1) << 8); }
constexpr int v_rd_off(int d0, int ks, int half) { return d0 * 512 + ks * 4096 + half * 2048; }
template <int OFF> __device__ __forceinline__ s16x4 tr_read(int vb) {
    s16x4 r; asm volatile("ds_read_b64_tr_b16 %0, %1 offset:%2" : "=&v"(r) : "v"(vb), "i"(OFF) : "memory"); return r;
}
template <int D0> __device__ __forceinline__ void pv_one(f32x16& od, int vb, bf16x8 pa0, bf16x8 pa1, bf16x8 pa2, bf16x8 pa3) {
    const s16x4 l0 = tr_read<v_rd_off(D0, 0, 0)>(vb), h0 = tr_read<v_rd_off(D0, 0, 1)>(vb), l1 = tr_read<v_rd_off(D0, 1, 0)>(vb), h1 = tr_read<v_rd_off(D0, 1, 1)>(vb);
    const s16x4 l2 = tr_read<v_rd_off(D0, 2, 0)>(vb), h2 = tr_read<v_rd_off(D0, 2, 1)>(vb), l3 = tr_read<v_rd_off(D0, 3, 0)>(vb), h3 = tr_read<v_rd_off(D0, 3, 1)>(vb);
    asm volatile("s_waitcnt lgkmcnt(0)" ::: "memory"); SBAR();
#define PK(Lo, Hi) (bf16x8){Lo[0], Lo[1], Lo[2], Lo[3], Hi[0], Hi[1], Hi[2], Hi[3]}
    od = __builtin_amdgcn_mfma_f32_32x32x16_bf16(pa0, PK(l0, h0), od, 0, 0, 0);
    od = __builtin_amdgcn_mfma_f32_32x32x16_bf16(pa1, PK(l1, h1), od, 0, 0, 0);
    od = __builtin_amdgcn_mfma_f32_32x32x16_bf16(pa2, PK(l2, h2), od, 0, 0, 0);
    od = __builtin_amdgcn_mfma_f32_32x32x16_bf16(pa3, PK(l3, h3), od, 0, 0, 0);
#undef PK
}
__device__ __forceinline__ void pv_d0(f32x16* o, int vb, bf16x8 pa0, bf16x8 pa1, bf16x8 pa2, bf16x8 pa3) {
    pv_one<0>(o[0], vb, pa0, pa1, pa2, pa3); pv_one<1>(o[1], vb, pa0, pa1, pa2, pa3); pv_one<2>(o[2], vb, pa0, pa1, pa2, pa3); pv_one<3>(o[3], vb, pa0, pa1, pa2, pa3);
}
template <bool DIRECT>
__device__ __forceinline__ void attn_unit(LAS unsigned char* lds, const bf16_t* QKV, const bf16_t* Z, int qrow0, int h, int crow0, int lrow0, int t0, int NT,
                                          float* Opart, float* Lse, bf16_t* MIX, const int tid) {
    const int wid = tid >> 6, lane = tid & 63, r32 = lane & 31, hi = lane >> 5;
    LAS unsigned char* V_lds = lds; LAS unsigned char* K_lds = lds + OFF_K;
    LAS float* ws = (LAS float*)(lds + OFF_WS) + wid * 64; LAS float* li_l = ws; LAS float* al_l = ws + 32;
    float m_reg = -1e30f, l_reg = 0; f32x16 o[4] = {}; bf16x8 qr[8];
    const bf16_t* Qw = QKV + (size_t)(qrow0 + wid * QBLK + r32) * NUP + h * 192 + hi * 8;
#pragma unroll
    for (int d0 = 0; d0 < 8; ++d0) qr[d0] = *(const bf16x8*)(Qw + d0 * 16);
    LAS unsigned char* qrp = lds + OFF_QR + wid * 4096 + r32 * 128; const int qsw = (r32 >> 1) & 7;
    int kq[4];
#pragma unroll
    for (int q = 0; q < 4; ++q) kq[q] = 384 * r32 + (((2 * q + hi) ^ qsw) << 4);
#pragma unroll
    for (int d0 = 8; d0 < 12; ++d0) *(LAS bf16x8*)(qrp + (((2 * (d0 - 8) + hi) ^ qsw) << 4)) = *(const bf16x8*)(Qw + d0 * 16);
    const int sr = tid >> 4, sc = (tid & 15) * 8;
    const int vst0 = v_st(sr, sc);
    const int kst0 = KSWZ(sr, sc * 2);
    const int krst = KSWZ(tid >> 3, 256 + (tid & 7) * 16);
    const unsigned voffV = (unsigned)(sr * NUP + sc) * 2u, voffR = (unsigned)((tid >> 3) * INWP + (tid & 7) * 8) * 2u;
    const char* Vb = (const char*)(QKV + 768 + h * 256 + 128); const char* Kb = (const char*)(QKV + 768 + h * 256); const char* Rb = (const char*)(Z + ZKR);
    const int vb0 = (int)(uintptr_t)V_lds + v_rd_base(lane);
    bf16x8 vs0, vs1, ks0, ks1, ks2;
#define ROW0(kt) (((t0) + (kt)) < 4 ? crow0 + 64 * ((t0) + (kt)) : lrow0 + 64 * ((t0) + (kt) - 4))
#define SLOADV(kt) do { const size_t _r0 = (size_t)__builtin_amdgcn_readfirstlane(ROW0(kt)); const char* _v = Vb + _r0 * (NUP * 2) + voffV; \
    vs0 = *(const bf16x8*)(_v); vs1 = *(const bf16x8*)(_v + 32 * NUP * 2); } while (0)
#define SLOADK(kt) do { const size_t _r0 = (size_t)__builtin_amdgcn_readfirstlane(ROW0(kt)); const char* _k = Kb + _r0 * (NUP * 2) + voffV; \
    ks0 = *(const bf16x8*)(_k); ks1 = *(const bf16x8*)(_k + 32 * NUP * 2); ks2 = *(const bf16x8*)(Rb + _r0 * (INWP * 2) + voffR); } while (0)
#define SLOAD(kt) do { SLOADV(kt); SLOADK(kt); } while (0)
#define SWRITE(b) do { *(LAS bf16x8*)(V_lds + (b) * SHM_V + vst0) = vs0; *(LAS bf16x8*)(V_lds + (b) * SHM_V + vst0 + 8192) = vs1; \
    *(LAS bf16x8*)(K_lds + (b) * SHM_K + kst0) = ks0; *(LAS bf16x8*)(K_lds + (b) * SHM_K + kst0 + 32 * 384) = ks1; *(LAS bf16x8*)(K_lds + (b) * SHM_K + krst) = ks2; } while (0)
#define SWAIT() asm volatile("s_waitcnt vmcnt(0)" ::: "memory")
#define RESC(a) do { if (__any((a) < 1.f)) { if (hi == 0) al_l[r32] = (a); asm volatile("s_waitcnt lgkmcnt(0)" ::: "memory"); \
    _Pragma("unroll") for (int d = 0; d < 4; ++d) _Pragma("unroll") for (int r = 0; r < 16; ++r) o[d][r] *= al_l[crow(r, hi)]; } } while (0)
    f32x16 pA0, pA1, pB0, pB1; float mnA, mnB, alA, alB; bf16x8 pa0, pa1, pa2, pa3;
    SLOAD(0); SWAIT(); SWRITE(0); __syncthreads();
    qkt(pA0, pA1, K_lds, qr, qrp, qsw, kq, hi); partialSM(pA0, pA1, m_reg, mnA, alA);
    SLOAD(1);
    SWAIT(); SWRITE(1); __syncthreads();
    for (int j = 1; j + 1 < NT; j += 2) {
        SBAR(); qkt(pB0, pB1, K_lds + SHM_K, qr, qrp, qsw, kq, hi);
        finishSM(pA0, pA1, alA, l_reg, pa0, pa1, pa2, pa3); SBAR();
        SLOADV(j + 1); SBAR();
        pv_d0(o, vb0, pa0, pa1, pa2, pa3); SBAR(); SLOADK(j + 1); SBAR(); partialSM(pB0, pB1, m_reg, mnB, alB);
        __syncthreads(); SWAIT(); SWRITE(0);
        RESC(alB); __syncthreads();
        SBAR(); qkt(pA0, pA1, K_lds, qr, qrp, qsw, kq, hi);
        finishSM(pB0, pB1, alB, l_reg, pa0, pa1, pa2, pa3); SBAR();
        SLOADV(j + 2); SBAR();
        pv_d0(o, vb0 + SHM_V, pa0, pa1, pa2, pa3); SBAR(); SLOADK(j + 2); SBAR(); partialSM(pA0, pA1, m_reg, mnA, alA);
        __syncthreads(); SWAIT(); SWRITE(1);
        RESC(alA); __syncthreads();
    }
    SBAR(); qkt(pB0, pB1, K_lds + SHM_K, qr, qrp, qsw, kq, hi);
    finishSM(pA0, pA1, alA, l_reg, pa0, pa1, pa2, pa3); SBAR();
    pv_d0(o, vb0, pa0, pa1, pa2, pa3); partialSM(pB0, pB1, m_reg, mnB, alB);
    __syncthreads(); RESC(alB);
    finishSM(pB0, pB1, alB, l_reg, pa0, pa1, pa2, pa3); SBAR();
    pv_d0(o, vb0 + SHM_V, pa0, pa1, pa2, pa3);
    if (hi == 0) li_l[r32] = l_reg; asm volatile("s_waitcnt lgkmcnt(0)" ::: "memory");
    float rli[16];
#pragma unroll
    for (int r = 0; r < 16; ++r) rli[r] = __builtin_amdgcn_rcpf(li_l[crow(r, hi)]);
    const int qw0 = qrow0 + wid * QBLK;
    if constexpr (DIRECT) {
#pragma unroll
        for (int r = 0; r < 16; ++r) { const int orow = crow(r, hi);
#pragma unroll
            for (int d0 = 0; d0 < 4; ++d0) MIX[(size_t)(qw0 + orow) * DM + 1536 + h * 128 + d0 * 32 + r32] = f2bf(o[d0][r] * rli[r]); }
    } else {
#pragma unroll
        for (int r = 0; r < 16; ++r) { const int orow = crow(r, hi);
#pragma unroll
            for (int d0 = 0; d0 < 4; ++d0) Opart[(size_t)(qw0 + orow) * 512 + h * 128 + d0 * 32 + r32] = o[d0][r] * rli[r]; }
        if (hi == 0) Lse[(size_t)(qw0 + r32) * 4 + h] = m_reg * (SCALE * 1.4426950408889634f) + __builtin_amdgcn_logf(l_reg);
    }
    __syncthreads();
#undef ROW0
#undef SLOAD
#undef SWRITE
#undef SWAIT
#undef RESC
}
#undef KSWZ
#undef SBAR
}

__device__ __forceinline__ void attn_combine(const Params& P, int tid, int G, int bid) {
    const float* OP = (const float*)(P.ws + WS_OP); const float* LS = (const float*)(P.ws + WS_LSE); bf16_t* MIX = (bf16_t*)(P.ws + WS_MIX);
    for (int i = bid * 512 + tid; i < ML * 64; i += G * 512) {
        const int row = i >> 6, rem = i & 63, h = rem >> 4, cg = (rem & 15) * 8;
        const float l1 = LS[(size_t)row * 4 + h], l2 = LS[((size_t)ML + row) * 4 + h], m = fmaxf(l1, l2);
        float w1 = __builtin_amdgcn_exp2f(l1 - m), w2 = __builtin_amdgcn_exp2f(l2 - m); const float inv = 1.0f / (w1 + w2); w1 *= inv; w2 *= inv;
        const float* a = OP + (size_t)row * 512 + h * 128 + cg; const float* b = OP + ((size_t)ML + row) * 512 + h * 128 + cg;
        const f32x4 a0 = *(const f32x4*)a, a1 = *(const f32x4*)(a + 4), b0 = *(const f32x4*)b, b1 = *(const f32x4*)(b + 4);
        const f32x4 o0 = a0 * w1 + b0 * w2, o1 = a1 * w1 + b1 * w2;
        u32x4 w; w.x = cvt_pk_bf16(o0[0], o0[1]); w.y = cvt_pk_bf16(o0[2], o0[3]); w.z = cvt_pk_bf16(o1[0], o1[1]); w.w = cvt_pk_bf16(o1[2], o1[3]);
        *(u32x4*)(MIX + (size_t)row * DM + 1536 + h * 128 + cg) = w;
    }
}

constexpr int PH_PER_LAYER = 9, N_PHASES = 2 + DEPTH * PH_PER_LAYER + 1;
typedef const __attribute__((address_space(4))) Params* KParams;
__global__ void __launch_bounds__(512, 2) mk_fwd(Params Pk) {
    extern __shared__ __attribute__((aligned(16))) unsigned char lds_raw[];
    LAS unsigned char* lds = (LAS unsigned char*)lds_raw;
    const int G = gridDim.x, bid = blockIdx.x;
    KParams kp0 = (KParams)__builtin_amdgcn_kernarg_segment_ptr();
    const int wave0 = __builtin_amdgcn_readfirstlane(threadIdx.x >> 6);
#define OPQ int tid; asm volatile("v_mbcnt_lo_u32_b32 %0, -1, 0\n\tv_mbcnt_hi_u32_b32 %0, -1, %0" : "=v"(tid)); tid |= wave0 << 6; const int lane = tid & 63, wave = __builtin_amdgcn_readfirstlane(tid >> 6); (void)lane; (void)wave; \
    KParams kp = kp0; asm volatile("" : "+s"(kp)); Params P; {   \
      const GAS float* const __attribute__((address_space(4)))* _q = (const GAS float* const __attribute__((address_space(4)))*)kp; const float** _d = (const float**)&P; \
      _Pragma("unroll") for (int _i = 0; _i < 28; ++_i) _d[_i] = (const float*)_q[_i]; P.ph_lo = kp->ph_lo; P.ph_hi = kp->ph_hi; } \
    unsigned char* const ws = P.ws; (void)ws;
    volatile LAS unsigned* MISC = (volatile LAS unsigned*)(lds + LDS_MISC);
    for (int u = threadIdx.x; u < 256; u += 512) ((LAS unsigned*)(lds + LDS_MISC))[u] = 0u;
    __syncthreads();
    const int lo = kp0->ph_lo, hi = kp0->ph_hi;
    XcdBarrier bar; bar.bar = (unsigned*)(kp0->ws + WS_CTL) + 1024; bar.x = 0; bar.st = nullptr;
    if (hi - lo > 1) bar = xcd_barrier_post((unsigned*)(kp0->ws + WS_CTL) + 1024, MISC + 8);
#define IN(k) (lo <= (k) && (k) < hi)
#define SEAM(k) do { if (IN(k) && IN((k) + 1)) xcd_barrier(bar); } while (0)
#define XRES ((float*)(ws + WS_XRES))
#define MODL ((const float*)(ws + WS_MODV) + (size_t)layer * 3 * 6 * DM)
#define RSTAT ((float*)(ws + WS_RSTAT) + (size_t)layer * MT * 2)
#define ROPE ((const f32x2*)(ws + WS_ROPE))
#define HB ((bf16_t*)(ws + WS_H))
#define ZB ((bf16_t*)(ws + WS_Z))
#define QKVB ((bf16_t*)(ws + WS_QKV))
#define MIXB ((bf16_t*)(ws + WS_MIX))
#define UB_ ((bf16_t*)(ws + WS_U))
#define SLAB ((float*)(ws + WS_GU))

    for (int rp = 0; rp < PREP(1); ++rp) { if (PHM(0) && IN(0)) { OPQ phase_p0a(P, lds, tid, lane, wave, G, bid); } if (rp + 1 < PREP(1)) { __syncthreads(); } } SEAM(0);
    if (PHM(1) && IN(1)) { OPQ phase_p0b(P, tid, G, bid); } SEAM(1);

    for (int layer = 0; layer < DEPTH; ++layer) {
        const int pb = 2 + layer * PH_PER_LAYER;
        const bool need_ctx = layer < DEPTH - 1;
        const int mrows = need_ctx ? MT : ML;

        for (int rp = 0; rp < PREP(3); ++rp) if (PHM(2) && IN(pb + 0)) { OPQ
            const float* xl = layer == 0 ? P.x : XRES; const float* xc = layer == 0 ? P.ctx : XRES + (size_t)ML * DM;
            phase_norm(lds, xl, xc, MODL, 1, 0, HB, true, SLAB, layer == 0 ? 0 : 11, MODL - (size_t)3 * 6 * DM + ((size_t)2 * 6 + 5) * DM, XRES + (size_t)ML * DM, tid, lane, wave, G, bid); } SEAM(pb + 0);
        for (int rp = 0; rp < PREP(5); ++rp) if (PHM(3) && IN(pb + 1)) { OPQ
            pg8::Gemm g{HB, (const bf16_t*)(ws + WS_WIN) + (size_t)layer * INWP * DM, MT, INWP, DM, DM, DM}; pg8::StaticOrder S; S.init(MT, INWP, G, bid);
            pg8::EpiIn E{ZB, rp == 0 ? RSTAT : (float*)(ws + WS_OP), ROPE};
            pg8::gemm_phase<pg8::EpiIn, pg8::StaticOrder>(lds, g, S, E, tid);
        } SEAM(pb + 1);
        for (int rp = 0; rp < PREP(2); ++rp) {
        for (int rq = 0; rq < PREP(8); ++rq) if (IN(pb + 2)) {
            { OPQ
            for (int r2 = 0; r2 < PREP(16); ++r2) if (PHM(4)) {
                pg8::Gemm g{ZB + ZCQ, (const bf16_t*)(ws + WS_WUP) + (size_t)layer * NUP * KUP, MT, NUP, KUP, INWP, KUP}; pg8::StaticOrder S; S.init(MT, NUP, G, bid);
                pg8::EpiUp E{QKVB, RSTAT, ROPE};
                pg8::gemm_phase<pg8::EpiUp, pg8::StaticOrder>(lds, g, S, E, tid);
            }
            constexpr int N_G1 = 2 * 4 * NCH, N_CF = MT / 16, N_SC = MT / 16;
            const int nup_units = (MT / 256) * (NUP / 256);
            int start = bid - (nup_units % G); if (start < 0) start += G;
#define FIRST_OF(base) ((base) + ((((start) - (base)) % G) + G) % G)
            for (int r2 = 0; r2 < PREP(11); ++r2) if (PHM(5)) for (int it = FIRST_OF(0); it < N_G1; it += G) gla_g1_item(lds, P, layer, it, tid, lane, wave);
            }
            { OPQ
            const int nup_units = (MT / 256) * (NUP / 256); constexpr int N_G1 = 2 * 4 * NCH, N_CF = MT / 16;
            int start = bid - (nup_units % G); if (start < 0) start += G;
            for (int r2 = 0; r2 < PREP(12); ++r2) if (PHM(6)) for (int it = FIRST_OF(N_G1); it < N_G1 + N_CF; it += G) conf_item(lds, P, layer, it - N_G1, tid, lane, wave);
            }
            { OPQ
            const int nup_units = (MT / 256) * (NUP / 256); constexpr int N_G1 = 2 * 4 * NCH, N_CF = MT / 16, N_SC = MT / 16;
            int start = bid - (nup_units % G); if (start < 0) start += G;
            for (int r2 = 0; r2 < PREP(17); ++r2) if (PHM(7)) for (int it = FIRST_OF(N_G1 + N_CF); it < N_G1 + N_CF + N_SC; it += G) sconv_item(P, layer, it - N_G1 - N_CF, tid);
#undef FIRST_OF
            }
        } SEAM(pb + 2);
        for (int rq = 0; rq < PREP(9); ++rq) if (IN(pb + 3)) { OPQ
            for (int r2 = 0; r2 < PREP(14); ++r2) if (PHM(8)) gla_g2(P, tid, G, bid);
            for (int r2 = 0; r2 < PREP(13); ++r2) if (PHM(9)) for (int u = bid; u < 256; u += G) {
                const int bh = u & 7, sub = u >> 3, b = bh >> 2, h = bh & 3, qb = sub >> 1, half = sub & 1;
                att::attn_unit<false>(lds, QKVB, ZB, b * SEQ + qb * 256, h, ML + b * CTX, b * SEQ, half * 34, 34,
                                      (float*)(ws + WS_OP) + (size_t)half * ML * 512, (float*)(ws + WS_LSE) + (size_t)half * ML * 4, MIXB, tid);
            }
        } SEAM(pb + 3);
        for (int rq = 0; rq < PREP(10); ++rq) if (IN(pb + 4)) { OPQ
            for (int r2 = 0; r2 < PREP(15); ++r2) if (PHM(10)) for (int it = bid; it < 2 * 4 * NCH; it += G) gla_g3_item(lds, P, layer, it, tid, lane, wave);
            for (int r2 = 0; r2 < PREP(18); ++r2) if (PHM(11)) attn_combine(P, tid, G, bid);
            if (PHM(12) && need_ctx) {
                int start = bid - ((2 * 4 * NCH) % G); if (start < 0) start += G;
                for (int u = start; u < 8; u += G) { const int b = u >> 2, h = u & 3;
                    att::attn_unit<true>(lds, QKVB, ZB, ML + b * CTX, h, ML + b * CTX, 0, 0, 4, nullptr, nullptr, MIXB, tid); }
            }
        } SEAM(pb + 4);
        }
        for (int rp = 0; rp < PREP(6); ++rp) if (PHM(13) && IN(pb + 5)) { OPQ
            const float* xl = layer == 0 ? P.x : XRES; const float* xc = layer == 0 ? P.ctx : XRES + (size_t)ML * DM;
            pg8::Gemm g{MIXB, (const bf16_t*)(ws + WS_WOUT) + (size_t)layer * DM * DM, ML, DM, DM, DM, DM}; pg8::StaticOrder S; S.init(ML, DM, G, bid);
            pg8::EpiRes E{xl, xc, rp == 0 ? XRES : (float*)(ws + WS_OP), MODL + 2 * DM};
            pg8::gemm_phase<pg8::EpiRes, pg8::StaticOrder>(lds, g, S, E, tid);
            if (need_ctx) {
                pg8::Gemm g2{MIXB + (size_t)ML * DM, (const bf16_t*)(ws + WS_WOUT) + (size_t)layer * DM * DM, MC, DM, 256, DM, DM}; pg8::SplitKOrder S2; S2.init(8, G, bid);
                pg8::EpiSlab E2{SLAB};
                pg8::gemm_phase<pg8::EpiSlab, pg8::SplitKOrder>(lds, g2, S2, E2, tid);
            }
        } SEAM(pb + 5);
        for (int rp = 0; rp < PREP(3); ++rp) if (PHM(2) && IN(pb + 6)) { OPQ
            const float* xc = layer == 0 ? P.ctx : XRES + (size_t)ML * DM;
            phase_norm(lds, XRES, xc, MODL, 4, 3, HB, need_ctx, SLAB, 8, MODL + ((size_t)2 * 6 + 2) * DM, XRES + (size_t)ML * DM, tid, lane, wave, G, bid); } SEAM(pb + 6);
        for (int rp = 0; rp < PREP(4); ++rp) if (PHM(14) && IN(pb + 7)) { OPQ
            pg8::Gemm g{HB, (const bf16_t*)(ws + WS_W13) + (size_t)layer * 2 * DFF * DM, mrows, 2 * DFF, DM, DM, DM}; pg8::StaticOrder S; S.init(mrows, 2 * DFF, G, bid);
            pg8::EpiSwiglu E{UB_};
            pg8::gemm_phase<pg8::EpiSwiglu, pg8::StaticOrder>(lds, g, S, E, tid);
        } SEAM(pb + 7);
        for (int rp = 0; rp < PREP(7); ++rp) if (PHM(15) && IN(pb + 8)) { OPQ
            pg8::Gemm g{UB_, (const bf16_t*)(ws + WS_W2) + (size_t)layer * DM * DFF, ML, DM, DFF, DFF, DFF}; pg8::StaticOrder S; S.init(ML, DM, G, bid);
            pg8::EpiRes E{XRES, XRES + (size_t)ML * DM, rp == 0 ? XRES : (float*)(ws + WS_OP), MODL + 5 * DM};
            pg8::gemm_phase<pg8::EpiRes, pg8::StaticOrder>(lds, g, S, E, tid);
            if (need_ctx) {
                pg8::Gemm g2{UB_ + (size_t)ML * DFF, (const bf16_t*)(ws + WS_W2) + (size_t)layer * DM * DFF, MC, DM, 512, DFF, DFF}; pg8::SplitKOrder S2; S2.init(11, G, bid);
                pg8::EpiSlab E2{SLAB};
                pg8::gemm_phase<pg8::EpiSlab, pg8::SplitKOrder>(lds, g2, S2, E2, tid);
            }
        } SEAM(pb + 8);
    }
    if (PHM(16) && IN(N_PHASES - 1)) { OPQ phase_final(XRES, P.final_g, P.out, lane, wave, G, bid); }
#undef IN
#undef SEAM
}

extern "C" void kernel_launch(void* const* d_in, const int* in_sizes, int n_in, void* d_out, int out_size, void* d_ws, size_t ws_size, hipStream_t stream) {
    static int grid = 0;
    if (grid == 0) {
        if (n_in != 26 || in_sizes[0] != ML * DM || out_size != ML * DM || ws_size < WS_END) {
            fprintf(stderr, "kernel_launch: shape mismatch: n_in %d in0 %d out %d ws %zu (need %zu); nothing launched\n", n_in, n_in > 0 ? in_sizes[0] : -1, out_size, ws_size, (size_t)WS_END); grid = -1; return; }
        int dev = 0, cus = 0, per_cu = 0;
        if (hipGetDevice(&dev) != hipSuccess || hipDeviceGetAttribute(&cus, hipDeviceAttributeMultiprocessorCount, dev) != hipSuccess) { fprintf(stderr, "kernel_launch: device query failed\n"); grid = -1; return; }
        if (hipFuncSetAttribute((const void*)mk_fwd, hipFuncAttributeMaxDynamicSharedMemorySize, LDS_BYTES) != hipSuccess) { fprintf(stderr, "kernel_launch: hipFuncSetAttribute failed\n"); grid = -1; return; }
        if (hipOccupancyMaxActiveBlocksPerMultiprocessor(&per_cu, (const void*)mk_fwd, 512, LDS_BYTES) != hipSuccess || per_cu < 1)
            fprintf(stderr, "kernel_launch: note: occupancy query reports %d workgroups per CU\n", per_cu);
        (void)hipGetLastError();
        grid = cus;
    }
    if (grid < 0) return;
    if (hipMemsetAsync((char*)d_ws + WS_CTL, 0, CTL_BYTES, stream) != hipSuccess) { fprintf(stderr, "kernel_launch: memset failed\n"); return; }
    Params p{};
    const float** pp = (const float**)&p;
    for (int i = 0; i < 26; ++i) pp[i] = (const float*)d_in[i];
    p.out = (float*)d_out; p.ws = (unsigned char*)d_ws;
#if MK_MULTI
    for (int ph = 0; ph < N_PHASES; ++ph) { p.ph_lo = ph; p.ph_hi = ph + 1; hipLaunchKernelGGL(mk_fwd, dim3(grid), dim3(512), LDS_BYTES, stream, p); }
#else
    p.ph_lo = 0; p.ph_hi = N_PHASES;
    hipLaunchKernelGGL(mk_fwd, dim3(grid), dim3(512), LDS_BYTES, stream, p);
#endif
    const hipError_t le = hipPeekAtLastError();
    if (le != hipSuccess) fprintf(stderr, "kernel_launch: launch failed: %s\n", hipGetErrorName(le));
}
```

Before: 4.865 ms.

## Software-pipeline GLA and conformer item loops with register prefetch of next item

The per-item GLA chunk-state, GLA output and conformer-conv functions become persistent per-block loops. Each loop loads the next item's raw Z rows into registers while the current item computes, and the GLA loops cache forget-gate weights across items that share a head. GLA items are re-decoded so that batch and head come from the low bits, which changes the item-to-block mapping. Sigmoid and SiLU now use the hardware exp2 and reciprocal builtins. The prefetch costs extra registers and may lower occupancy.

```diff
diff --git a/kernel.hip b/kernel.hip
--- a/kernel.hip
+++ b/kernel.hip
@@ -69,8 +69,8 @@
     for (int o = 1; o < 64; o <<= 1) v += __shfl_xor(v, o);
     return v;
 }
-__device__ __forceinline__ float sigmoidf_(float x) { return 1.0f / (1.0f + __expf(-x)); }
-__device__ __forceinline__ float siluf_(float x) { return x / (1.0f + __expf(-x)); }
+__device__ __forceinline__ float sigmoidf_(float x) { return __builtin_amdgcn_rcpf(1.0f + __builtin_amdgcn_exp2f(-1.4426950408889634f * x)); }
+__device__ __forceinline__ float siluf_(float x) { return x * __builtin_amdgcn_rcpf(1.0f + __builtin_amdgcn_exp2f(-1.4426950408889634f * x)); }
 __device__ __forceinline__ float dot4(const f32x4& v) { return (v[0] * v[0] + v[1] * v[1]) + (v[2] * v[2] + v[3] * v[3]); }
 #define LDS_WAIT() asm volatile("s_waitcnt lgkmcnt(0)" ::: "memory")
 #define VM_WAIT() asm volatile("s_waitcnt vmcnt(0)" ::: "memory")
@@ -589,28 +589,37 @@
 constexpr int GL_LR = 111616;
 constexpr int GL_TOT = 119808;
 __device__ __forceinline__ int gla_row0(int b, int id) { return id < 4 ? ML + b * CTX + id * 64 : b * SEQ + (id - 4) * 64; }
+struct GlaRaw { u32x4 q0, q1, k0, k1, v0, v1, l0, l1, ga, gb; };
 template <bool WITH_Q>
-__device__ __forceinline__ void gla_stage(LAS unsigned char* lds, const bf16_t* Z, int row0, int h, int tid) {
+__device__ __forceinline__ void gla_load_raw(GlaRaw& R, const bf16_t* Z, int row0, int h, int tid) {
     const int t = tid >> 3, dg = (tid & 7) * 16;
     const bf16_t* zr = Z + (size_t)(row0 + t) * INWP + h * 128 + dg;
-    const u32x4 k0 = *(const u32x4*)(zr + ZK), k1 = *(const u32x4*)(zr + ZK + 8), v0 = *(const u32x4*)(zr + ZV), v1 = *(const u32x4*)(zr + ZV + 8);
-    u32x4 q0 = {0u, 0u, 0u, 0u}, q1 = q0; if (WITH_Q) { q0 = *(const u32x4*)(zr + ZQ); q1 = *(const u32x4*)(zr + ZQ + 8); }
-    u32x4 l0 = {0u, 0u, 0u, 0u}, l1 = l0;
-    if (tid < 128) { const bf16_t* lp = Z + (size_t)(row0 + (tid >> 1)) * INWP + ZLR + (tid & 1) * 8; l0 = *(const u32x4*)lp; l1 = *(const u32x4*)(lp + 16); }
-    *(LAS u32x4*)(lds + GL_RK + t * 256 + dg * 2) = k0; *(LAS u32x4*)(lds + GL_RK + t * 256 + dg * 2 + 16) = k1;
-    *(LAS u32x4*)(lds + GL_RV + t * 256 + dg * 2) = v0; *(LAS u32x4*)(lds + GL_RV + t * 256 + dg * 2 + 16) = v1;
-    if (WITH_Q) { *(LAS u32x4*)(lds + GL_RQ + t * 256 + dg * 2) = q0; *(LAS u32x4*)(lds + GL_RQ + t * 256 + dg * 2 + 16) = q1; }
-    if (tid < 128) { LAS float* LR = (LAS float*)(lds + GL_LR) + (tid >> 1) * 16 + (tid & 1) * 8;
+    R.k0 = *(const u32x4*)(zr + ZK); R.k1 = *(const u32x4*)(zr + ZK + 8); R.v0 = *(const u32x4*)(zr + ZV); R.v1 = *(const u32x4*)(zr + ZV + 8);
+    if (WITH_Q) { R.q0 = *(const u32x4*)(zr + ZQ); R.q1 = *(const u32x4*)(zr + ZQ + 8); R.ga = *(const u32x4*)(zr + ZG); R.gb = *(const u32x4*)(zr + ZG + 8); }
+    const bf16_t* lp = Z + (size_t)(row0 + ((tid & 127) >> 1)) * INWP + ZLR + (tid & 1) * 8;
+    R.l0 = *(const u32x4*)lp; R.l1 = *(const u32x4*)(lp + 16);
+}
+template <bool WITH_Q>
+__device__ __forceinline__ void gla_store_raw(LAS unsigned char* lds, const GlaRaw& R, int tid) {
+    const int t = tid >> 3, dg = (tid & 7) * 16;
+    *(LAS u32x4*)(lds + GL_RK + t * 256 + dg * 2) = R.k0; *(LAS u32x4*)(lds + GL_RK + t * 256 + dg * 2 + 16) = R.k1;
+    *(LAS u32x4*)(lds + GL_RV + t * 256 + dg * 2) = R.v0; *(LAS u32x4*)(lds + GL_RV + t * 256 + dg * 2 + 16) = R.v1;
+    if (WITH_Q) { *(LAS u32x4*)(lds + GL_RQ + t * 256 + dg * 2) = R.q0; *(LAS u32x4*)(lds + GL_RQ + t * 256 + dg * 2 + 16) = R.q1; }
+    if (tid < 128) { LAS float* LR = (LAS float*)(lds + GL_LR) + (tid >> 1) * 16 + (tid & 1) * 8; const u32x4 l0 = R.l0, l1 = R.l1;
         LR[0] = bflo(l0.x); LR[1] = bfhi(l0.x); LR[2] = bflo(l0.y); LR[3] = bfhi(l0.y); LR[4] = bflo(l0.z); LR[5] = bfhi(l0.z); LR[6] = bflo(l0.w); LR[7] = bfhi(l0.w);
         LAS float* L1 = LR + 1024;
         L1[0] = bflo(l1.x); L1[1] = bfhi(l1.x); L1[2] = bflo(l1.y); L1[3] = bfhi(l1.y); L1[4] = bflo(l1.z); L1[5] = bfhi(l1.z); L1[6] = bflo(l1.w); L1[7] = bfhi(l1.w); }
 }
-__device__ __forceinline__ void gla_decay_local(LAS unsigned char* lds, const float* fgup  , const float* fgb  , int h, int dir, int tid, float (&p)[16]) {
+struct GlaFg { float w[16]; float b; };
+__device__ __forceinline__ void gla_load_fg(GlaFg& F, const float* fgup  , const float* fgb  , int h, int tid) {
+    const int d = tid & 127;
+#pragma unroll
+    for (int r = 0; r < 16; ++r) F.w[r] = fgup[r * 512 + h * 128 + d];
+    F.b = fgb[h * 128 + d];
+}
+__device__ __forceinline__ void gla_decay_local(LAS unsigned char* lds, const GlaFg& F, int dir, int tid, float (&p)[16]) {
     const int d = tid & 127, seg = tid >> 7;
-    float fg[16];
-#pragma unroll
-    for (int r = 0; r < 16; ++r) fg[r] = fgup[r * 512 + h * 128 + d];
-    const float fb = fgb[h * 128 + d];
+    const float (&fg)[16] = F.w; const float fb = F.b;
     const LAS float* LR = (const LAS float*)(lds + GL_LR) + dir * 1024 + seg * 256;
 #pragma unroll
     for (int i = 0; i < 16; ++i) { float x = fb;
@@ -647,44 +656,53 @@
     LAS u32x4* dst = (LAS u32x4*)(lds + GL_VT + e * 144 + seg * 32);
     dst[0] = (u32x4){w[0], w[1], w[2], w[3]}; dst[1] = (u32x4){w[4], w[5], w[6], w[7]};
 }
-__device__ __forceinline__ void gla_g1_item(LAS unsigned char* lds, const Params& P, int layer, int item, int tid, int lane, int wave) {
+__device__ __forceinline__ void gla_item_decode(int item, int& b, int& h, int& id) { const int bh = item & 7; id = item >> 3; b = bh >> 2; h = bh & 3; }
+__device__ __forceinline__ void gla_g1_loop(LAS unsigned char* lds, const Params& P, int layer, int first, int nitems, int G, int tid, int lane, int wave) {
+    if (first >= nitems) return;
     const bf16_t* Z = (const bf16_t*)(P.ws + WS_Z);
-    const int id = item % NCH, h = (item / NCH) & 3, b = item / (4 * NCH);
-    const int row0 = gla_row0(b, id);
-    gla_stage<false>(lds, Z, row0, h, tid);
-    __syncthreads();
     LAS bf16_t* KH = (LAS bf16_t*)(lds + GL_QT);
     const LAS bf16_t* VT = (const LAS bf16_t*)(lds + GL_VT);
     const int d = tid & 127, seg = tid >> 7;
-    for (int dir = 0; dir < 2; ++dir) {
-        const int seq = (b * 4 + h) * 2 + dir;
-        float p[16];
-        gla_decay_local(lds, P.fg_up + ((size_t)layer * 2 + dir) * 16 * 512, P.fg_b + ((size_t)layer * 2 + dir) * 512, h, dir, tid, p);
+    int b, h, id; gla_item_decode(first, b, h, id);
+    GlaRaw R; gla_load_raw<false>(R, Z, gla_row0(b, id), h, tid);
+    GlaFg F0, F1; int fh = -1;
+    for (int it = first; it < nitems; it += G) {
+        gla_item_decode(it, b, h, id);
+        if (h != fh) { fh = h; gla_load_fg(F0, P.fg_up + ((size_t)layer * 2 + 0) * 16 * 512, P.fg_b + ((size_t)layer * 2 + 0) * 512, h, tid); gla_load_fg(F1, P.fg_up + ((size_t)layer * 2 + 1) * 16 * 512, P.fg_b + ((size_t)layer * 2 + 1) * 512, h, tid); }
+        gla_store_raw<false>(lds, R, tid);
         __syncthreads();
-        const float blast = gla_offsets(lds, dir, tid, p);
-        {
-            const LAS bf16_t* RK = (const LAS bf16_t*)(lds + GL_RK) + (16 * seg) * 128 + d;
-            unsigned w[8];
-#pragma unroll
-            for (int i = 0; i < 8; ++i) w[i] = cvt_pk_bf16(bf2f(RK[(2 * i) * 128]) * __expf(blast - p[2 * i]), bf2f(RK[(2 * i + 1) * 128]) * __expf(blast - p[2 * i + 1]));
-            LAS u32x4* dst = (LAS u32x4*)(lds + GL_QT + d * 144 + seg * 32);
-            dst[0] = (u32x4){w[0], w[1], w[2], w[3]}; dst[1] = (u32x4){w[4], w[5], w[6], w[7]};
-            if (dir == 0) gla_build_vT(lds, tid);
-            if (seg == 0) ((float*)(P.ws + WS_GD))[((size_t)seq * NCH + id) * 128 + d] = __expf(blast);
+        if (it + G < nitems) { int b2, h2, id2; gla_item_decode(it + G, b2, h2, id2); gla_load_raw<false>(R, Z, gla_row0(b2, id2), h2, tid); }
+#pragma unroll
+        for (int dir = 0; dir < 2; ++dir) {
+            const int seq = (b * 4 + h) * 2 + dir;
+            float p[16];
+            gla_decay_local(lds, dir == 0 ? F0 : F1, dir, tid, p);
+            __syncthreads();
+            const float blast = gla_offsets(lds, dir, tid, p);
+            {
+                const LAS bf16_t* RK = (const LAS bf16_t*)(lds + GL_RK) + (16 * seg) * 128 + d;
+                unsigned w[8];
+#pragma unroll
+                for (int i = 0; i < 8; ++i) w[i] = cvt_pk_bf16(bf2f(RK[(2 * i) * 128]) * __expf(blast - p[2 * i]), bf2f(RK[(2 * i + 1) * 128]) * __expf(blast - p[2 * i + 1]));
+                LAS u32x4* dst = (LAS u32x4*)(lds + GL_QT + d * 144 + seg * 32);
+                dst[0] = (u32x4){w[0], w[1], w[2], w[3]}; dst[1] = (u32x4){w[4], w[5], w[6], w[7]};
+                if (dir == 0) gla_build_vT(lds, tid);
+                if (seg == 0) ((float*)(P.ws + WS_GD))[((size_t)seq * NCH + id) * 128 + d] = __expf(blast);
+            }
+            __syncthreads();
+            {
+                const int eb = wave >> 1, r32 = lane & 31, hi = lane >> 5;
+                float* U = (float*)(P.ws + WS_GU) + ((size_t)seq * NCH + id) * 16384;
+#pragma unroll
+                for (int q = 0; q < 2; ++q) { const int db = 2 * (wave & 1) + q; f32x16 acc = {};
+#pragma unroll
+                    for (int kk = 0; kk < 4; ++kk) { const bf16x8 av = *(const LAS bf16x8*)(VT + (32 * eb + r32) * 72 + 16 * kk + 8 * hi), bv = *(const LAS bf16x8*)(KH + (32 * db + r32) * 72 + 16 * kk + 8 * hi);
+                        acc = __builtin_amdgcn_mfma_f32_32x32x16_bf16(av, bv, acc, 0, 0, 0); }
+#pragma unroll
+                    for (int r = 0; r < 16; ++r) { const int e = 32 * eb + (r & 3) + 8 * (r >> 2) + 4 * hi; U[e * 128 + 32 * db + r32] = acc[r]; } }
+            }
+            __syncthreads();
         }
-        __syncthreads();
-        {
-            const int eb = wave >> 1, r32 = lane & 31, hi = lane >> 5;
-            float* U = (float*)(P.ws + WS_GU) + ((size_t)seq * NCH + id) * 16384;
-#pragma unroll
-            for (int q = 0; q < 2; ++q) { const int db = 2 * (wave & 1) + q; f32x16 acc = {};
-#pragma unroll
-                for (int kk = 0; kk < 4; ++kk) { const bf16x8 av = *(const LAS bf16x8*)(VT + (32 * eb + r32) * 72 + 16 * kk + 8 * hi), bv = *(const LAS bf16x8*)(KH + (32 * db + r32) * 72 + 16 * kk + 8 * hi);
-                    acc = __builtin_amdgcn_mfma_f32_32x32x16_bf16(av, bv, acc, 0, 0, 0); }
-#pragma unroll
-                for (int r = 0; r < 16; ++r) { const int e = 32 * eb + (r & 3) + 8 * (r >> 2) + 4 * hi; U[e * 128 + 32 * db + r32] = acc[r]; } }
-        }
-        __syncthreads();
     }
 }
 __device__ __forceinline__ void gla_g2(const Params& P, int tid, int G, int bid) {
@@ -702,123 +720,137 @@
         }
     }
 }
-__device__ __forceinline__ void gla_g3_item(LAS unsigned char* lds, const Params& P, int layer, int item, int tid, int lane, int wave) {
+__device__ __forceinline__ void gla_g3_loop(LAS unsigned char* lds, const Params& P, int layer, int first, int nitems, int G, int tid, int lane, int wave) {
+    if (first >= nitems) return;
     const bf16_t* Z = (const bf16_t*)(P.ws + WS_Z);
-    const int id = item % NCH, h = (item / NCH) & 3, b = item / (4 * NCH);
-    const int row0 = gla_row0(b, id);
     const int r32 = lane & 31, hi = lane >> 5, rb = wave >> 2, cb = wave & 3;
     const int d = tid & 127, seg = tid >> 7;
-    const u32x4* gsrc = (const u32x4*)(Z + (size_t)(row0 + (tid >> 3)) * INWP + ZG + h * 128 + (tid & 7) * 16); const u32x4 ga = gsrc[0], gb = gsrc[1];
-    gla_stage<true>(lds, Z, row0, h, tid);
-    __syncthreads();
     LAS bf16_t* QT = (LAS bf16_t*)(lds + GL_QT); LAS bf16_t* KT = (LAS bf16_t*)(lds + GL_KT); LAS bf16_t* PP = (LAS bf16_t*)(lds + GL_PP);
     const LAS bf16_t* VT = (const LAS bf16_t*)(lds + GL_VT);
-    f32x16 o = {};
-    for (int dir = 0; dir < 2; ++dir) {
-        const int seq = (b * 4 + h) * 2 + dir;
-        const bf16_t* Sg = (const bf16_t*)(P.ws + WS_GS) + ((size_t)seq * NCH + id) * 16384 + (size_t)(32 * cb + r32) * 128 + 8 * hi;
-        bf16x8 sf[8];
-#pragma unroll
-        for (int kk = 0; kk < 8; ++kk) sf[kk] = *(const bf16x8*)(Sg + 16 * kk);
-        float p[16];
-        gla_decay_local(lds, P.fg_up + ((size_t)layer * 2 + dir) * 16 * 512, P.fg_b + ((size_t)layer * 2 + dir) * 512, h, dir, tid, p);
+    int b, h, id; gla_item_decode(first, b, h, id);
+    GlaRaw R; gla_load_raw<true>(R, Z, gla_row0(b, id), h, tid);
+    GlaFg F0, F1; int fh = -1;
+    for (int it = first; it < nitems; it += G) {
+        gla_item_decode(it, b, h, id);
+        const int row0 = gla_row0(b, id);
+        if (h != fh) { fh = h; gla_load_fg(F0, P.fg_up + ((size_t)layer * 2 + 0) * 16 * 512, P.fg_b + ((size_t)layer * 2 + 0) * 512, h, tid); gla_load_fg(F1, P.fg_up + ((size_t)layer * 2 + 1) * 16 * 512, P.fg_b + ((size_t)layer * 2 + 1) * 512, h, tid); }
+        const u32x4 ga = R.ga, gb = R.gb;
+        gla_store_raw<true>(lds, R, tid);
+        bf16x8 sf0[8], sf1[8];
+        { const bf16_t* Sg = (const bf16_t*)(P.ws + WS_GS) + ((size_t)((b * 4 + h) * 2) * NCH + id) * 16384 + (size_t)(32 * cb + r32) * 128 + 8 * hi;
+#pragma unroll
+          for (int kk = 0; kk < 8; ++kk) { sf0[kk] = *(const bf16x8*)(Sg + 16 * kk); sf1[kk] = *(const bf16x8*)(Sg + (size_t)NCH * 16384 + 16 * kk); } }
         __syncthreads();
-        (void)gla_offsets(lds, dir, tid, p);
+        if (it + G < nitems) { int b2, h2, id2; gla_item_decode(it + G, b2, h2, id2); gla_load_raw<true>(R, Z, gla_row0(b2, id2), h2, tid); }
+        f32x16 o = {};
+#pragma unroll
+        for (int dir = 0; dir < 2; ++dir) {
+            float p[16];
+            gla_decay_local(lds, dir == 0 ? F0 : F1, dir, tid, p);
+            __syncthreads();
+            (void)gla_offsets(lds, dir, tid, p);
+            {
+                const LAS bf16_t* RQ = (const LAS bf16_t*)(lds + GL_RQ) + (16 * seg) * 128 + d; const LAS bf16_t* RK = (const LAS bf16_t*)(lds + GL_RK) + (16 * seg) * 128 + d;
+#pragma unroll
+                for (int i = 0; i < 16; ++i) { const int t = 16 * seg + i;
+                    QT[t * 136 + d] = f2bf(bf2f(RQ[i * 128]) * (0.08838834764831845f * __expf(p[i])));
+                    KT[t * 136 + d] = f2bf(bf2f(RK[i * 128]) * __expf(fminf(-p[i], 80.f))); }
+                if (dir == 0) gla_build_vT(lds, tid);
+            }
+            __syncthreads();
+            {
+                const int bi = wave >> 1, fr = lane & 15, fq = lane >> 4;
+#pragma unroll
+                for (int q = 0; q < 2; ++q) { const int bj = 2 * (wave & 1) + q; f32x4 acc = {0.f, 0.f, 0.f, 0.f};
+#pragma unroll
+                    for (int kk = 0; kk < 4; ++kk) { const bf16x8 av = *(const LAS bf16x8*)(QT + (16 * bi + fr) * 136 + 32 * kk + 8 * fq), bv = *(const LAS bf16x8*)(KT + (16 * bj + fr) * 136 + 32 * kk + 8 * fq);
+                        acc = __builtin_amdgcn_mfma_f32_16x16x32_bf16(av, bv, acc, 0, 0, 0); }
+                    const int jt = 16 * bj + fr;
+#pragma unroll
+                    for (int r = 0; r < 4; ++r) { const int itk = 16 * bi + 4 * fq + r; const bool keep = dir == 0 ? (jt <= itk) : (jt >= itk); PP[itk * 72 + jt] = f2bf(keep ? acc[r] : 0.f); } }
+            }
+            __syncthreads();
+            {
+#pragma unroll
+                for (int kk = 0; kk < 4; ++kk) { const bf16x8 av = *(const LAS bf16x8*)(PP + (32 * rb + r32) * 72 + 16 * kk + 8 * hi), bv = *(const LAS bf16x8*)(VT + (32 * cb + r32) * 72 + 16 * kk + 8 * hi);
+                    o = __builtin_amdgcn_mfma_f32_32x32x16_bf16(av, bv, o, 0, 0, 0); }
+#pragma unroll
+                for (int kk = 0; kk < 8; ++kk) { const bf16x8 av = *(const LAS bf16x8*)(QT + (32 * rb + r32) * 136 + 16 * kk + 8 * hi);
+                    o = __builtin_amdgcn_mfma_f32_32x32x16_bf16(av, dir == 0 ? sf0[kk] : sf1[kk], o, 0, 0, 0); }
+            }
+            __syncthreads();
+        }
+        LAS float* OS = (LAS float*)(lds + GL_RQ);
+#pragma unroll
+        for (int r = 0; r < 16; ++r) { const int t = 32 * rb + (r & 3) + 8 * (r >> 2) + 4 * hi; OS[t * 132 + 32 * cb + r32] = o[r]; }
+        __syncthreads();
         {
-            const LAS bf16_t* RQ = (const LAS bf16_t*)(lds + GL_RQ) + (16 * seg) * 128 + d; const LAS bf16_t* RK = (const LAS bf16_t*)(lds + GL_RK) + (16 * seg) * 128 + d;
-#pragma unroll
-            for (int i = 0; i < 16; ++i) { const int t = 16 * seg + i;
-                QT[t * 136 + d] = f2bf(bf2f(RQ[i * 128]) * (0.08838834764831845f * __expf(p[i])));
-                KT[t * 136 + d] = f2bf(bf2f(RK[i * 128]) * __expf(fminf(-p[i], 80.f))); }
-            if (dir == 0) gla_build_vT(lds, tid);
+            const int t = tid >> 3, eg = (tid & 7) * 16;
+            f32x4 v[4]; float ss = 0.f;
+#pragma unroll
+            for (int q = 0; q < 4; ++q) { v[q] = *(const LAS f32x4*)(OS + t * 132 + eg + 4 * q); ss += dot4(v[q]); }
+            ss += __shfl_xor(ss, 1); ss += __shfl_xor(ss, 2); ss += __shfl_xor(ss, 4);
+            const float rstd = rsqrtf(ss * (1.0f / 128.0f) + EPS);
+            const unsigned gw[8] = {ga.x, ga.y, ga.z, ga.w, gb.x, gb.y, gb.z, gb.w};
+            const float* og = P.onorm_g + layer * 128 + eg;
+            unsigned ow[8];
+#pragma unroll
+            for (int i = 0; i < 8; ++i) { const float g0 = bflo(gw[i]), g1 = bfhi(gw[i]);
+                const float o0 = v[i >> 1][(i & 1) * 2] * rstd * og[2 * i] * siluf_(g0), o1 = v[i >> 1][(i & 1) * 2 + 1] * rstd * og[2 * i + 1] * siluf_(g1);
+                ow[i] = cvt_pk_bf16(o0, o1); }
+            bf16_t* mp = (bf16_t*)(P.ws + WS_MIX) + (size_t)(row0 + t) * DM + h * 128 + eg;
+            *(u32x4*)(mp) = (u32x4){ow[0], ow[1], ow[2], ow[3]}; *(u32x4*)(mp + 8) = (u32x4){ow[4], ow[5], ow[6], ow[7]};
         }
         __syncthreads();
-        {
-            const int bi = wave >> 1, fr = lane & 15, fq = lane >> 4;
-#pragma unroll
-            for (int q = 0; q < 2; ++q) { const int bj = 2 * (wave & 1) + q; f32x4 acc = {0.f, 0.f, 0.f, 0.f};
-#pragma unroll
-                for (int kk = 0; kk < 4; ++kk) { const bf16x8 av = *(const LAS bf16x8*)(QT + (16 * bi + fr) * 136 + 32 * kk + 8 * fq), bv = *(const LAS bf16x8*)(KT + (16 * bj + fr) * 136 + 32 * kk + 8 * fq);
-                    acc = __builtin_amdgcn_mfma_f32_16x16x32_bf16(av, bv, acc, 0, 0, 0); }
-                const int jt = 16 * bj + fr;
-#pragma unroll
-                for (int r = 0; r < 4; ++r) { const int it = 16 * bi + 4 * fq + r; const bool keep = dir == 0 ? (jt <= it) : (jt >= it); PP[it * 72 + jt] = f2bf(keep ? acc[r] : 0.f); } }
-        }
-        __syncthreads();
-        {
-#pragma unroll
-            for (int kk = 0; kk < 4; ++kk) { const bf16x8 av = *(const LAS bf16x8*)(PP + (32 * rb + r32) * 72 + 16 * kk + 8 * hi), bv = *(const LAS bf16x8*)(VT + (32 * cb + r32) * 72 + 16 * kk + 8 * hi);
-                o = __builtin_amdgcn_mfma_f32_32x32x16_bf16(av, bv, o, 0, 0, 0); }
-#pragma unroll
-            for (int kk = 0; kk < 8; ++kk) { const bf16x8 av = *(const LAS bf16x8*)(QT + (32 * rb + r32) * 136 + 16 * kk + 8 * hi);
-                o = __builtin_amdgcn_mfma_f32_32x32x16_bf16(av, sf[kk], o, 0, 0, 0); }
-        }
-        __syncthreads();
-    }
-    LAS float* OS = (LAS float*)(lds + GL_RQ);
-#pragma unroll
-    for (int r = 0; r < 16; ++r) { const int t = 32 * rb + (r & 3) + 8 * (r >> 2) + 4 * hi; OS[t * 132 + 32 * cb + r32] = o[r]; }
-    __syncthreads();
-    {
-        const int t = tid >> 3, eg = (tid & 7) * 16;
-        f32x4 v[4]; float ss = 0.f;
-#pragma unroll
-        for (int q = 0; q < 4; ++q) { v[q] = *(const LAS f32x4*)(OS + t * 132 + eg + 4 * q); ss += dot4(v[q]); }
-        ss += __shfl_xor(ss, 1); ss += __shfl_xor(ss, 2); ss += __shfl_xor(ss, 4);
-        const float rstd = rsqrtf(ss * (1.0f / 128.0f) + EPS);
-        const unsigned gw[8] = {ga.x, ga.y, ga.z, ga.w, gb.x, gb.y, gb.z, gb.w};
-        const float* og = P.onorm_g + layer * 128 + eg;
-        unsigned ow[8];
-#pragma unroll
-        for (int i = 0; i < 8; ++i) { const float g0 = bflo(gw[i]), g1 = bfhi(gw[i]);
-            const float o0 = v[i >> 1][(i & 1) * 2] * rstd * og[2 * i] * siluf_(g0), o1 = v[i >> 1][(i & 1) * 2 + 1] * rstd * og[2 * i + 1] * siluf_(g1);
-            ow[i] = cvt_pk_bf16(o0, o1); }
-        bf16_t* mp = (bf16_t*)(P.ws + WS_MIX) + (size_t)(row0 + t) * DM + h * 128 + eg;
-        *(u32x4*)(mp) = (u32x4){ow[0], ow[1], ow[2], ow[3]}; *(u32x4*)(mp + 8) = (u32x4){ow[4], ow[5], ow[6], ow[7]};
-    }
-    __syncthreads();
-}
-
-__device__ __forceinline__ void conf_item(LAS unsigned char* lds, const Params& P, int layer, int item, int tid, int lane, int wave) {
-    const bf16_t* Z = (const bf16_t*)(P.ws + WS_Z);
+    }
+}
+
+struct ConfRaw { u32x4 a[6], g[6]; };
+__device__ __forceinline__ void conf_load(ConfRaw& R, const bf16_t* Z, int item, int tid) {
     const int r0 = item * 16;
     const int s0 = r0 < ML ? (r0 & ~(SEQ - 1)) : ML + ((r0 - ML) & ~(CTX - 1)), s1 = s0 + (r0 < ML ? SEQ : CTX);
+#pragma unroll
+    for (int i = 0; i < 6; ++i) { const int pc = tid + 512 * i, rr = pc >> 6, ch = pc & 63, row = r0 - 15 + rr;
+        const bool ok = (pc < 46 * 64) && row >= s0 && row < s1; const bf16_t* zp = Z + (size_t)(ok ? row : s0) * INWP + ch * 8;
+        R.a[i] = *(const u32x4*)(zp + ZCA); R.g[i] = *(const u32x4*)(zp + ZCG);
+        if (!ok) R.a[i] = (u32x4){0u, 0u, 0u, 0u}; }
+}
+__device__ __forceinline__ void conf_loop(LAS unsigned char* lds, const Params& P, int layer, int first, int nitems, int G, int tid, int lane, int wave) {
+    if (first >= nitems) return;
+    const bf16_t* Z = (const bf16_t*)(P.ws + WS_Z);
     LAS float* UB = (LAS float*)lds;
     LAS float* YB = (LAS float*)(lds + 46 * 512 * 4);
     const int c = tid;
-    u32x4 av[6], gv[6];
-#pragma unroll
-    for (int i = 0; i < 6; ++i) { const int pc = tid + 512 * i, rr = pc >> 6, ch = pc & 63, row = r0 - 15 + rr;
-        const bool ok = (pc < 46 * 64) && row >= s0 && row < s1; const bf16_t* zp = Z + (size_t)(ok ? row : s0) * INWP + ch * 8;
-        av[i] = *(const u32x4*)(zp + ZCA); gv[i] = *(const u32x4*)(zp + ZCG);
-        if (!ok) { av[i] = (u32x4){0u, 0u, 0u, 0u}; } }
+    ConfRaw R; conf_load(R, Z, first, tid);
     float w[31];
 #pragma unroll
     for (int j = 0; j < 31; ++j) w[j] = P.conf_dw[((size_t)layer * 31 + j) * 512 + c];
     const float bias = P.conf_dw_b[layer * 512 + c];
-#pragma unroll
-    for (int i = 0; i < 6; ++i) { const int pc = tid + 512 * i, rr = pc >> 6, ch = pc & 63;
-        if (pc < 46 * 64) { const unsigned aw[4] = {av[i].x, av[i].y, av[i].z, av[i].w}, gw[4] = {gv[i].x, gv[i].y, gv[i].z, gv[i].w};
-            f32x4 u0, u1;
-            u0[0] = bflo(aw[0]) * sigmoidf_(bflo(gw[0])); u0[1] = bfhi(aw[0]) * sigmoidf_(bfhi(gw[0])); u0[2] = bflo(aw[1]) * sigmoidf_(bflo(gw[1])); u0[3] = bfhi(aw[1]) * sigmoidf_(bfhi(gw[1]));
-            u1[0] = bflo(aw[2]) * sigmoidf_(bflo(gw[2])); u1[1] = bfhi(aw[2]) * sigmoidf_(bfhi(gw[2])); u1[2] = bflo(aw[3]) * sigmoidf_(bflo(gw[3])); u1[3] = bfhi(aw[3]) * sigmoidf_(bfhi(gw[3]));
-            *(LAS f32x4*)(UB + rr * 512 + ch * 8) = u0; *(LAS f32x4*)(UB + rr * 512 + ch * 8 + 4) = u1; } }
-    __syncthreads();
-#pragma unroll
-    for (int g8 = 0; g8 < 2; ++g8) {
-        float win[38];
-#pragma unroll
-        for (int i = 0; i < 38; ++i) win[i] = UB[(g8 * 8 + i) * 512 + c];
-#pragma unroll
-        for (int r = 0; r < 8; ++r) { float y = bias;
-#pragma unroll
-            for (int j = 0; j < 31; ++j) y += w[j] * win[r + j];
-            YB[(g8 * 8 + r) * 512 + c] = y; }
-    }
-    __syncthreads();
-    {
-        const float* lg = P.conf_ln_g + layer * 512 + 8 * lane; const float* lb = P.conf_ln_b + layer * 512 + 8 * lane;
-        const f32x4 g0 = *(const f32x4*)lg, g1 = *(const f32x4*)(lg + 4), b0 = *(const f32x4*)lb, b1 = *(const f32x4*)(lb + 4);
+    const float* lg = P.conf_ln_g + layer * 512 + 8 * lane; const float* lb = P.conf_ln_b + layer * 512 + 8 * lane;
+    const f32x4 g0 = *(const f32x4*)lg, g1 = *(const f32x4*)(lg + 4), b0 = *(const f32x4*)lb, b1 = *(const f32x4*)(lb + 4);
+    for (int it = first; it < nitems; it += G) {
+        const int r0 = it * 16;
+#pragma unroll
+        for (int i = 0; i < 6; ++i) { const int pc = tid + 512 * i, rr = pc >> 6, ch = pc & 63;
+            if (pc < 46 * 64) { const unsigned aw[4] = {R.a[i].x, R.a[i].y, R.a[i].z, R.a[i].w}, gw[4] = {R.g[i].x, R.g[i].y, R.g[i].z, R.g[i].w};
+                f32x4 u0, u1;
+                u0[0] = bflo(aw[0]) * sigmoidf_(bflo(gw[0])); u0[1] = bfhi(aw[0]) * sigmoidf_(bfhi(gw[0])); u0[2] = bflo(aw[1]) * sigmoidf_(bflo(gw[1])); u0[3] = bfhi(aw[1]) * sigmoidf_(bfhi(gw[1]));
+                u1[0] = bflo(aw[2]) * sigmoidf_(bflo(gw[2])); u1[1] = bfhi(aw[2]) * sigmoidf_(bfhi(gw[2])); u1[2] = bflo(aw[3]) * sigmoidf_(bflo(gw[3])); u1[3] = bfhi(aw[3]) * sigmoidf_(bfhi(gw[3]));
+                *(LAS f32x4*)(UB + rr * 512 + ch * 8) = u0; *(LAS f32x4*)(UB + rr * 512 + ch * 8 + 4) = u1; } }
+        __syncthreads();
+        if (it + G < nitems) conf_load(R, Z, it + G, tid);
+#pragma unroll
+        for (int g8 = 0; g8 < 2; ++g8) {
+            float win[38];
+#pragma unroll
+            for (int i = 0; i < 38; ++i) win[i] = UB[(g8 * 8 + i) * 512 + c];
+#pragma unroll
+            for (int r = 0; r < 8; ++r) { float y = bias;
+#pragma unroll
+                for (int j = 0; j < 31; ++j) y += w[j] * win[r + j];
+                YB[(g8 * 8 + r) * 512 + c] = y; }
+        }
+        __syncthreads();
 #pragma unroll
         for (int q = 0; q < 2; ++q) { const int t = 2 * wave + q;
             f32x4 y0 = *(const LAS f32x4*)(YB + t * 512 + 8 * lane), y1 = *(const LAS f32x4*)(YB + t * 512 + 8 * lane + 4);
@@ -828,8 +860,8 @@
             y0 = y0 * rstd * g0 + b0; y1 = y1 * rstd * g1 + b1;
             u32x4 o; o.x = cvt_pk_bf16(siluf_(y0[0]), siluf_(y0[1])); o.y = cvt_pk_bf16(siluf_(y0[2]), siluf_(y0[3])); o.z = cvt_pk_bf16(siluf_(y1[0]), siluf_(y1[1])); o.w = cvt_pk_bf16(siluf_(y1[2]), siluf_(y1[3]));
             *(u32x4*)((bf16_t*)(P.ws + WS_MIX) + (size_t)(r0 + t) * DM + 512 + 8 * lane) = o; }
-    }
-    __syncthreads();
+        __syncthreads();
+    }
 }
 __device__ __forceinline__ void sconv_item(const Params& P, int layer, int item, int tid) {
     const bf16_t* Z = (const bf16_t*)(P.ws + WS_Z);
@@ -1056,7 +1088,7 @@
     XcdBarrier bar; bar.bar = (unsigned*)(kp0->ws + WS_CTL) + 1024; bar.x = 0; bar.st = nullptr;
     if (hi - lo > 1) bar = xcd_barrier_post((unsigned*)(kp0->ws + WS_CTL) + 1024, MISC + 8);
 #define IN(k) (lo <= (k) && (k) < hi)
-#define SEAM(k) do { if (IN(k) && IN((k) + 1)) xcd_barrier(bar); } while (0)
+#define SEAM(k) do { if (IN(k) && IN((k) + 1)) { xcd_barrier(bar); if (PROBE_ID == 21) xcd_barrier(bar); } } while (0)
 #define XRES ((float*)(ws + WS_XRES))
 #define MODL ((const float*)(ws + WS_MODV) + (size_t)layer * 3 * 6 * DM)
 #define RSTAT ((float*)(ws + WS_RSTAT) + (size_t)layer * MT * 2)
@@ -1096,12 +1128,12 @@
             const int nup_units = (MT / 256) * (NUP / 256);
             int start = bid - (nup_units % G); if (start < 0) start += G;
 #define FIRST_OF(base) ((base) + ((((start) - (base)) % G) + G) % G)
-            for (int r2 = 0; r2 < PREP(11); ++r2) if (PHM(5)) for (int it = FIRST_OF(0); it < N_G1; it += G) gla_g1_item(lds, P, layer, it, tid, lane, wave);
+            for (int r2 = 0; r2 < PREP(11); ++r2) if (PHM(5)) gla_g1_loop(lds, P, layer, FIRST_OF(0), N_G1, G, tid, lane, wave);
             }
             { OPQ
             const int nup_units = (MT / 256) * (NUP / 256); constexpr int N_G1 = 2 * 4 * NCH, N_CF = MT / 16;
             int start = bid - (nup_units % G); if (start < 0) start += G;
-            for (int r2 = 0; r2 < PREP(12); ++r2) if (PHM(6)) for (int it = FIRST_OF(N_G1); it < N_G1 + N_CF; it += G) conf_item(lds, P, layer, it - N_G1, tid, lane, wave);
+            for (int r2 = 0; r2 < PREP(12); ++r2) if (PHM(6)) conf_loop(lds, P, layer, FIRST_OF(N_G1) - N_G1, N_CF, G, tid, lane, wave);
             }
             { OPQ
             const int nup_units = (MT / 256) * (NUP / 256); constexpr int N_G1 = 2 * 4 * NCH, N_CF = MT / 16, N_SC = MT / 16;
@@ -1119,7 +1151,7 @@
             }
         } SEAM(pb + 3);
         for (int rq = 0; rq < PREP(10); ++rq) if (IN(pb + 4)) { OPQ
-            for (int r2 = 0; r2 < PREP(15); ++r2) if (PHM(10)) for (int it = bid; it < 2 * 4 * NCH; it += G) gla_g3_item(lds, P, layer, it, tid, lane, wave);
+            for (int r2 = 0; r2 < PREP(15); ++r2) if (PHM(10)) gla_g3_loop(lds, P, layer, bid, 2 * 4 * NCH, G, tid, lane, wave);
             for (int r2 = 0; r2 < PREP(18); ++r2) if (PHM(11)) attn_combine(P, tid, G, bid);
             if (PHM(12) && need_ctx) {
                 int start = bid - ((2 * 4 * NCH) % G); if (start < 0) start += G;
```

Result: no change. 4.785 ms (-1.6%).
